# Kernel optimization log

Hardware: AMD Instinct MI355X
Metric: run time of the kernel (lower is better)

Reference implementation:

```python
"""Two layers of a hybrid autoregressive decoder trunk, with parallel head groups in the Hymba style.

Inputs:
  x         (BATCH, SEQ, D_MODEL)      residual stream
  mem       (BATCH, MEM_LEN, D_MODEL)  fixed memory tokens
  positions (BATCH, SEQ) int32         absolute token positions, used for rotary
  plus per-layer parameters stacked on a leading DEPTH axis.
Output:
  (BATCH, SEQ, D_MODEL), final-RMSNorm'd trunk output.

Each layer (macaron):
  x += 1/2 * SwiGLU(RMSNorm(x))
  h = RMSNorm(x); one combined projection h @ w_in, whose columns are split into
      A: differential attention (4 heads)
      B: LongNet dilated sliding window (6 heads, branches (128,1),(512,4),(2048,16))
      C: MoBA block-sparse attention (6 heads, blocks of 256, top-3 + own block)
  The head groups are concatenated and passed through one output projection: x += concat @ w_out
  x += memory cross-attention(RMSNorm(x), RMSNorm(mem)) with 4 heads
  x += 1/2 * SwiGLU(RMSNorm(x))
final RMSNorm.
"""
import math
import jax, jax.numpy as jnp
from jax import lax

D_MODEL = 1024
BATCH = 16
SEQ = 2048
DEPTH = 2

HEAD_DIM = 64
N_HEADS = D_MODEL // HEAD_DIM
A_HEADS = 4
B_HEADS = 6
C_HEADS = N_HEADS - A_HEADS - B_HEADS
A_WIDTH = A_HEADS * HEAD_DIM
B_WIDTH = B_HEADS * HEAD_DIM
C_WIDTH = C_HEADS * HEAD_DIM
A_QK_DIM = HEAD_DIM // 2
ROPE_THETA = 500000.0
ROPE_FRACTION = 4
DILATED_BRANCHES = ((128, 1), (512, 4), (2048, 16))
DENSE_Q_BLOCK = 128
MOBA_BLOCK = 256
MOBA_TOP_K = 3
MOBA_Q_CHUNK = 16
MEM_LEN = 256
MEM_HEADS = 4
MEM_HEAD_DIM = 64
MEM_WIDTH = MEM_HEADS * MEM_HEAD_DIM
D_FF = 2816
NORM_EPS = 1e-6
NEG_INF = -1e30
POS_OFFSET_MAX = 4096


def rms_norm(x, g):
    xf = x.astype(jnp.float32)
    y = xf * lax.rsqrt(jnp.mean(xf * xf, axis=-1, keepdims=True) + NORM_EPS)
    return (y * g.astype(jnp.float32)).astype(x.dtype)


def swiglu(h, w_gate, w_up, w_down):
    return (jax.nn.silu(h @ w_gate) * (h @ w_up)) @ w_down


def rotary_tables(positions, rot_dim):
    inv_freq = ROPE_THETA ** (-jnp.arange(0, rot_dim, 2, dtype=jnp.float32) / rot_dim)
    ang = positions.astype(jnp.float32)[..., None] * inv_freq
    return jnp.cos(ang), jnp.sin(ang)


def apply_partial_rotary(x, cos, sin):
    r = 2 * cos.shape[-1]
    c = cos[:, :, None, :].astype(x.dtype)
    s = sin[:, :, None, :].astype(x.dtype)
    x1, x2, xp = x[..., : r // 2], x[..., r // 2: r], x[..., r:]
    return jnp.concatenate([x1 * c - x2 * s, x2 * c + x1 * s, xp], axis=-1)


def differential_attention(q, k, v, lam, subln_g, lam_init):
    """q, k: (B,S,H,2*dq) = [map1 | map2]; v: (B,S,H,dv). Dense causal, swept over query blocks."""
    S = q.shape[1]
    dq = q.shape[-1] // 2
    scale = dq ** -0.5
    q1, q2 = q[..., :dq] * scale, q[..., dq:] * scale
    k1, k2 = k[..., :dq], k[..., dq:]
    outs = []
    for i in range(S // DENSE_Q_BLOCK):
        q_lo, q_hi = i * DENSE_Q_BLOCK, (i + 1) * DENSE_Q_BLOCK
        mask = jnp.arange(q_hi)[None, :] <= jnp.arange(q_lo, q_hi)[:, None]
        s1 = jnp.einsum('bqhd,bkhd->bhqk', q1[:, q_lo:q_hi], k1[:, :q_hi]).astype(jnp.float32)
        s2 = jnp.einsum('bqhd,bkhd->bhqk', q2[:, q_lo:q_hi], k2[:, :q_hi]).astype(jnp.float32)
        p1 = jax.nn.softmax(jnp.where(mask, s1, NEG_INF), axis=-1)
        p2 = jax.nn.softmax(jnp.where(mask, s2, NEG_INF), axis=-1)
        a = (p1 - lam * p2).astype(v.dtype)
        outs.append(jnp.einsum('bhqk,bkhd->bqhd', a, v[:, :q_hi]))
    o = jnp.concatenate(outs, axis=1)
    return rms_norm(o, subln_g) * (1.0 - lam_init)


def dilated_branch(q, k, v, window, dilation):
    """Causal dilated window: query t attends t, t-d, ..., t-window (keys gathered by stride d).
    q,k,v: (B,S,H,dh) -> out (B,S,H,dh), log softmax denominator (B,S,H)."""
    B_, S, H, dh = q.shape
    L = S // dilation
    span = window // dilation
    Lp = -(-L // span) * span
    nb = Lp // span

    def to_sub(t):
        t = t.reshape(B_, L, dilation, H, dh).transpose(0, 2, 3, 1, 4)
        t = jnp.pad(t, ((0, 0), (0, 0), (0, 0), (0, Lp - L), (0, 0)))
        return t.reshape(B_, dilation, H, nb, span, dh)

    qb = to_sub(q) * dh ** -0.5
    kb, vb = to_sub(k), to_sub(v)
    prev = lambda t: jnp.pad(t, ((0, 0), (0, 0), (0, 0), (1, 0), (0, 0), (0, 0)))[:, :, :, :-1]
    kk = jnp.concatenate([prev(kb), kb], axis=4)
    vv = jnp.concatenate([prev(vb), vb], axis=4)
    s = jnp.einsum('brhnqd,brhnkd->brhnqk', qb, kk).astype(jnp.float32)
    qi = jnp.arange(span)[:, None] + span
    ki = jnp.arange(2 * span)[None, :]
    rel = qi - ki
    band = (rel >= 0) & (rel <= span)
    has_prev = (jnp.arange(nb) > 0)[:, None, None] | (ki >= span)[None]
    s = jnp.where(band[None] & has_prev, s, NEG_INF)
    lse = jax.nn.logsumexp(s, axis=-1)
    p = jnp.exp(s - lse[..., None]).astype(v.dtype)
    o = jnp.einsum('brhnqk,brhnkd->brhnqd', p, vv)
    o = o.reshape(B_, dilation, H, Lp, dh)[:, :, :, :L].transpose(0, 3, 1, 2, 4).reshape(B_, S, H, dh)
    lse = lse.reshape(B_, dilation, H, Lp)[..., :L].transpose(0, 3, 1, 2).reshape(B_, S, H)
    return o, lse


def dilated_attention(q, k, v):
    """LongNet mixture of dilations: branches merged with weights s_i / sum_j s_j (softmax denominators)."""
    outs, lses = [], []
    for window, dilation in DILATED_BRANCHES:
        o, lse = dilated_branch(q, k, v, window, dilation)
        outs.append(o)
        lses.append(lse)
    w = jax.nn.softmax(jnp.stack(lses, axis=0), axis=0)
    o = jnp.einsum('nbsh,nbshd->bshd', w, jnp.stack(outs, axis=0).astype(jnp.float32))
    return o.astype(q.dtype)


def moba_attention(q, k, v):
    """MoBA: each query takes its own block (causal) plus top-min(3, #past) fully-past blocks
    scored by q . mean_block(k); selected blocks' keys/values are gathered. q,k,v: (B,S,H,dh)."""
    B_, S, H, dh = q.shape
    nblk = -(-S // MOBA_BLOCK)
    Sp = nblk * MOBA_BLOCK

    def prep(t):
        return jnp.pad(t, ((0, 0), (0, Sp - S), (0, 0), (0, 0))).transpose(0, 2, 1, 3)

    qh = prep(q) * dh ** -0.5
    kh, vh = prep(k), prep(v)
    qb = qh.reshape(B_, H, nblk, MOBA_BLOCK, dh)
    kb = kh.reshape(B_, H, nblk, MOBA_BLOCK, dh)
    vb = vh.reshape(B_, H, nblk, MOBA_BLOCK, dh)

    s_own = jnp.einsum('bhnqd,bhnkd->bhnqk', qb, kb).astype(jnp.float32)
    causal = jnp.tril(jnp.ones((MOBA_BLOCK, MOBA_BLOCK), dtype=bool))
    s_own = jnp.where(causal, s_own, NEG_INF)
    lse_own = jax.nn.logsumexp(s_own, axis=-1)
    o_own = jnp.einsum('bhnqk,bhnkd->bhnqd', jnp.exp(s_own - lse_own[..., None]).astype(v.dtype), vb)
    o_own = o_own.reshape(B_, H, Sp, dh)
    lse_own = lse_own.reshape(B_, H, Sp)

    k_mean = jnp.mean(kb.astype(jnp.float32), axis=3)
    gate = jnp.einsum('bhsd,bhnd->bhsn', qh.astype(jnp.float32), k_mean)
    q_blk = jnp.arange(Sp) // MOBA_BLOCK
    is_past = jnp.arange(nblk)[None, :] < q_blk[:, None]
    gate = jnp.where(is_past, gate, -jnp.inf)
    n_sel = min(MOBA_TOP_K, nblk)
    _, sel = lax.top_k(gate, n_sel)
    sel_ok = sel < q_blk[:, None]

    n_chunks = Sp // MOBA_Q_CHUNK

    def chunks(t):
        return jnp.moveaxis(t.reshape(B_, H, n_chunks, MOBA_Q_CHUNK, *t.shape[3:]), 2, 0)

    bi = jnp.arange(B_)[:, None, None, None]
    hi = jnp.arange(H)[None, :, None, None]

    def attend_selected(args):
        qc, sc, okc = args
        kg = kb[bi, hi, sc]
        vg = vb[bi, hi, sc]
        s = jnp.einsum('bhqd,bhqnkd->bhqnk', qc, kg).astype(jnp.float32)
        s = jnp.where(okc[..., None], s, NEG_INF).reshape(B_, H, MOBA_Q_CHUNK, n_sel * MOBA_BLOCK)
        lse = jax.nn.logsumexp(s, axis=-1)
        p = jnp.exp(s - lse[..., None]).reshape(B_, H, MOBA_Q_CHUNK, n_sel, MOBA_BLOCK)
        o = jnp.einsum('bhqnk,bhqnkd->bhqd', p.astype(vg.dtype), vg)
        return o, lse

    o_sel, lse_sel = lax.map(attend_selected, (chunks(qh), chunks(sel), chunks(sel_ok)))
    o_sel = jnp.moveaxis(o_sel, 0, 2).reshape(B_, H, Sp, dh)
    lse_sel = jnp.moveaxis(lse_sel, 0, 2).reshape(B_, H, Sp)

    m = jnp.maximum(lse_own, lse_sel)
    w_own = jnp.exp(lse_own - m)[..., None]
    w_sel = jnp.exp(lse_sel - m)[..., None]
    o = (w_own * o_own.astype(jnp.float32) + w_sel * o_sel.astype(jnp.float32)) / (w_own + w_sel)
    return o.astype(q.dtype).transpose(0, 2, 1, 3)[:, :S]


def memory_cross_attention(h, m, w_q, w_kv, w_o):
    B_, S, _ = h.shape
    M = m.shape[1]
    q = (h @ w_q).reshape(B_, S, MEM_HEADS, MEM_HEAD_DIM) * MEM_HEAD_DIM ** -0.5
    kv = (m @ w_kv).reshape(B_, M, 2, MEM_HEADS, MEM_HEAD_DIM)
    k, v = kv[:, :, 0], kv[:, :, 1]
    s = jnp.einsum('bshd,bmhd->bhsm', q, k).astype(jnp.float32)
    p = jax.nn.softmax(s, axis=-1).astype(v.dtype)
    o = jnp.einsum('bhsm,bmhd->bshd', p, v).reshape(B_, S, MEM_WIDTH)
    return o @ w_o


def setup_inputs(seed: int = 0) -> dict:
    key = jax.random.key(seed)
    ks = iter(jax.random.split(key, 40))
    L, D, F = DEPTH, D_MODEL, D_FF

    def nrm(shape, fan_in):
        return jax.random.normal(next(ks), shape, jnp.float32) * fan_in ** -0.5

    def gain(shape):
        return 1.0 + 0.01 * jax.random.normal(next(ks), shape, jnp.float32)

    x = jax.random.normal(next(ks), (BATCH, SEQ, D), jnp.float32)
    mem = jax.random.normal(next(ks), (BATCH, MEM_LEN, D), jnp.float32)
    positions = (jnp.arange(SEQ, dtype=jnp.int32)[None, :]
                 + jax.random.randint(next(ks), (BATCH, 1), 0, POS_OFFSET_MAX, dtype=jnp.int32))
    return {
        "x": x,
        "mem": mem,
        "positions": positions,
        "ffn1_norm": gain((L, D)),
        "ffn1_w_gate": nrm((L, D, F), D),
        "ffn1_w_up": nrm((L, D, F), D),
        "ffn1_w_down": nrm((L, F, D), F),
        "mix_norm": gain((L, D)),
        "w_in": nrm((L, D, 3 * D), D),
        "w_out": nrm((L, D, D), D),
        "diff_lambda_q1": 0.1 * jax.random.normal(next(ks), (L, A_QK_DIM), jnp.float32),
        "diff_lambda_k1": 0.1 * jax.random.normal(next(ks), (L, A_QK_DIM), jnp.float32),
        "diff_lambda_q2": 0.1 * jax.random.normal(next(ks), (L, A_QK_DIM), jnp.float32),
        "diff_lambda_k2": 0.1 * jax.random.normal(next(ks), (L, A_QK_DIM), jnp.float32),
        "diff_subln": gain((L, HEAD_DIM)),
        "memq_norm": gain((L, D)),
        "memkv_norm": gain((L, D)),
        "mem_w_q": nrm((L, D, MEM_WIDTH), D),
        "mem_w_kv": nrm((L, D, 2 * MEM_WIDTH), D),
        "mem_w_o": nrm((L, MEM_WIDTH, D), MEM_WIDTH),
        "ffn2_norm": gain((L, D)),
        "ffn2_w_gate": nrm((L, D, F), D),
        "ffn2_w_up": nrm((L, D, F), D),
        "ffn2_w_down": nrm((L, F, D), F),
        "final_norm": gain((D,)),
    }


def reference(x, mem, positions, ffn1_norm, ffn1_w_gate, ffn1_w_up, ffn1_w_down, mix_norm, w_in, w_out,
              diff_lambda_q1, diff_lambda_k1, diff_lambda_q2, diff_lambda_k2, diff_subln,
              memq_norm, memkv_norm, mem_w_q, mem_w_kv, mem_w_o,
              ffn2_norm, ffn2_w_gate, ffn2_w_up, ffn2_w_down, final_norm):
    B_, S, D = x.shape
    cos_a, sin_a = rotary_tables(positions, A_QK_DIM // ROPE_FRACTION)
    cos_h, sin_h = rotary_tables(positions, HEAD_DIM // ROPE_FRACTION)
    widths = (A_WIDTH, A_WIDTH, A_WIDTH, B_WIDTH, B_WIDTH, B_WIDTH, C_WIDTH, C_WIDTH, C_WIDTH)
    split_at = [sum(widths[:i + 1]) for i in range(len(widths) - 1)]

    for l in range(DEPTH):
        lam_init = 0.8 - 0.6 * math.exp(-0.3 * l)

        x = x + 0.5 * swiglu(rms_norm(x, ffn1_norm[l]), ffn1_w_gate[l], ffn1_w_up[l], ffn1_w_down[l])

        h = rms_norm(x, mix_norm[l])
        qa, ka, va, qb, kb, vb, qc, kc, vc = jnp.split(h @ w_in[l], split_at, axis=-1)

        qa = apply_partial_rotary(qa.reshape(B_, S, 2 * A_HEADS, A_QK_DIM), cos_a, sin_a).reshape(B_, S, A_HEADS, HEAD_DIM)
        ka = apply_partial_rotary(ka.reshape(B_, S, 2 * A_HEADS, A_QK_DIM), cos_a, sin_a).reshape(B_, S, A_HEADS, HEAD_DIM)
        va = va.reshape(B_, S, A_HEADS, HEAD_DIM)
        lam = (jnp.exp(jnp.sum(diff_lambda_q1[l].astype(jnp.float32) * diff_lambda_k1[l].astype(jnp.float32)))
               - jnp.exp(jnp.sum(diff_lambda_q2[l].astype(jnp.float32) * diff_lambda_k2[l].astype(jnp.float32)))
               + lam_init)
        o_a = differential_attention(qa, ka, va, lam, diff_subln[l], lam_init)

        qb = apply_partial_rotary(qb.reshape(B_, S, B_HEADS, HEAD_DIM), cos_h, sin_h)
        kb = apply_partial_rotary(kb.reshape(B_, S, B_HEADS, HEAD_DIM), cos_h, sin_h)
        o_b = dilated_attention(qb, kb, vb.reshape(B_, S, B_HEADS, HEAD_DIM))

        qc = apply_partial_rotary(qc.reshape(B_, S, C_HEADS, HEAD_DIM), cos_h, sin_h)
        kc = apply_partial_rotary(kc.reshape(B_, S, C_HEADS, HEAD_DIM), cos_h, sin_h)
        o_c = moba_attention(qc, kc, vc.reshape(B_, S, C_HEADS, HEAD_DIM))

        mixed = jnp.concatenate([o_a.reshape(B_, S, A_WIDTH), o_b.reshape(B_, S, B_WIDTH),
                                 o_c.reshape(B_, S, C_WIDTH)], axis=-1)
        x = x + mixed @ w_out[l]

        x = x + memory_cross_attention(rms_norm(x, memq_norm[l]), rms_norm(mem, memkv_norm[l]),
                                       mem_w_q[l], mem_w_kv[l], mem_w_o[l])

        x = x + 0.5 * swiglu(rms_norm(x, ffn2_norm[l]), ffn2_w_gate[l], ffn2_w_up[l], ffn2_w_down[l])

    return rms_norm(x, final_norm)
```

## Files before the change

kernel.hip:

```cpp
#include <hip/hip_runtime.h>
#include <hip/hip_cooperative_groups.h>
#include <cstdio>
#include <cstdint>
namespace cg = cooperative_groups;

#define DI __device__ __forceinline__
#define LAS __attribute__((address_space(3)))
typedef unsigned short bf16_t;
typedef short bf16x8 __attribute__((ext_vector_type(8)));
typedef short s16x4 __attribute__((ext_vector_type(4)));
typedef float f32x4 __attribute__((ext_vector_type(4)));
typedef float f32x2 __attribute__((ext_vector_type(2)));
typedef float f32x16 __attribute__((ext_vector_type(16)));
typedef unsigned u32x4 __attribute__((ext_vector_type(4)));
typedef unsigned u32x2 __attribute__((ext_vector_type(2)));
typedef __bf16 bf2_t __attribute__((ext_vector_type(2)));

constexpr int BATCH = 16, SEQ = 2048, D = 1024, MTOK = BATCH * SEQ, FF = 2816, MEMLEN = 256, MROWS = BATCH * MEMLEN, NQKV = 3072;
constexpr int COL_QA = 0, COL_KA = 256, COL_VA = 512, COL_QB = 768, COL_KB = 1152, COL_VB = 1536, COL_QC = 1920, COL_KC = 2304, COL_VC = 2688;
constexpr float EPS = 1e-6f;
constexpr float LOG2E = 1.4426950408889634f;

constexpr size_t MiB = 1u << 20;
constexpr size_t WS_MISC = 0;
constexpr size_t WS_COSH = 1 * MiB, WS_SINH = 2 * MiB, WS_COSA = 3 * MiB, WS_SINA = 3 * MiB + 512 * 1024;
constexpr size_t WS_W = 4 * MiB;
constexpr size_t WS_H = 48 * MiB;
constexpr size_t WS_LSE = 120 * MiB;
constexpr size_t WS_BIG = 123 * MiB;
constexpr size_t WS_MIXED = 315 * MiB;
constexpr size_t WS_VT = 379 * MiB;
constexpr size_t WS_END = 491 * MiB;
constexpr size_t W_GU1 = 0, W_DN1 = W_GU1 + (size_t)2 * FF * D, W_GU2 = W_DN1 + (size_t)D * FF, W_DN2 = W_GU2 + (size_t)2 * FF * D,
                 W_IN = W_DN2 + (size_t)D * FF, W_OUT = W_IN + (size_t)NQKV * D, W_MQ = W_OUT + (size_t)D * D, W_MKV = W_MQ + (size_t)256 * D,
                 W_MO = W_MKV + (size_t)512 * D, W_ENDE = W_MO + (size_t)D * 256;
static_assert(W_ENDE * 2 <= 44 * MiB, "weights fit");
constexpr size_t BIG_MEMN = 0, BIG_KVM = 8 * MiB, BIG_VTM = 12 * MiB, BIG_QM = 16 * MiB, BIG_OM = 32 * MiB;

DI unsigned pk2(float a, float b) { f32x2 v = {a, b}; bf2_t r = __builtin_convertvector(v, bf2_t); return __builtin_bit_cast(unsigned, r); }
DI float bf2f(short s) { return __uint_as_float(((unsigned)(unsigned short)s) << 16); }
DI float bfu2f(bf16_t s) { return __uint_as_float(((unsigned)s) << 16); }
DI bf16_t f2bf(float f) { return (bf16_t)(pk2(f, 0.f) & 0xffffu); }
DI float wave_sum(float v) {
#pragma unroll
    for (int o = 1; o < 64; o <<= 1) v += __shfl_xor(v, o);
    return v;
}

namespace pg8 {
constexpr int BM = 256, BK = 64, HALF = 128, HTB = HALF * BK * 2, STAGE_BYTES = 8 * HTB, NXCD = 8, WGM = 8;
DI int lds_byte(int r, int c) { const int st = (r >> 4) * 2 + (c >> 5), rr = r & 15, cc = c & 31, ob = rr * 64 + cc * 2; return st * 1024 + (ob ^ (((ob >> 9) & 1) << 5)); }
DI void stage_rc(int b, int& R, int& C) { const int st = b / 1024, sb = b % 1024, swz = sb ^ (((sb >> 9) & 1) << 5); R = (st >> 1) * 16 + swz / 64; C = (st & 1) * 32 + (swz % 64) / 2; }
DI int perm32(int rho) { const int n = rho >> 4, i = rho & 15; return 8 * (i >> 2) + 4 * n + (i & 3); }
struct Unit { int pm, pn; };
struct Gemm { const bf16_t* A; const bf16_t* Bt; int M, N, K; };
struct StaticOrder {
    int nM, nN, nwg, G, c;
    DI void init(int M, int N, int G_, int c_) { nM = M / BM; nN = N / BM; nwg = nM * nN; G = G_; c = c_; }
    DI bool next(int i, Unit& u) const {
        const long L = (long)i * G + c; if (L >= nwg) return false;
        int wgid = (int)L; { const int q = nwg / NXCD, r = nwg % NXCD, xcd = wgid % NXCD, off = wgid / NXCD; wgid = (xcd < r ? xcd * (q + 1) : r * (q + 1) + (xcd - r) * q) + off; }
        const int nig = WGM * nN, gid = wgid / nig, fm = gid * WGM, gsz = (nM - fm) < WGM ? (nM - fm) : WGM;
        u.pm = fm + ((wgid % nig) % gsz); u.pn = (wgid % nig) / gsz; return true;
    }
};
DI unsigned cvt_pk_bf16(float lo, float hi) { unsigned r; asm volatile("v_cvt_pk_bf16_f32 %0, %1, %2" : "=v"(r) : "v"(lo), "v"(hi)); return r; }

struct EpiStore {
    static constexpr bool PERM = true;
    bf16_t* O; int ldc;
    DI void operator()(const f32x4 (&acc)[2][2][4][2], const Unit& u, int wr, int wc, int fr, int fq) const {
        const int row0 = u.pm * BM + wr * 64 + fr, col0 = u.pn * BM + wc * 32 + 8 * fq;
#pragma unroll
        for (int ai = 0; ai < 2; ++ai)
#pragma unroll
            for (int m = 0; m < 4; ++m) { bf16_t* rowp = O + (size_t)(row0 + ai * HALF + m * 16) * ldc + col0;
#pragma unroll
                for (int bj = 0; bj < 2; ++bj) { const f32x4 v0 = acc[ai][bj][m][0], v1 = acc[ai][bj][m][1];
                    u32x4 w; w.x = cvt_pk_bf16(v0[0], v0[1]); w.y = cvt_pk_bf16(v0[2], v0[3]); w.z = cvt_pk_bf16(v1[0], v1[1]); w.w = cvt_pk_bf16(v1[2], v1[3]);
                    *(u32x4*)(rowp + bj * HALF) = w; } }
    }
};
DI float silu_mul(float g, float u) { const float e = __builtin_amdgcn_exp2f(-g * LOG2E); return g * __builtin_amdgcn_rcpf(1.0f + e) * u; }
struct EpiSwiglu {
    static constexpr bool PERM = true;
    bf16_t* O;
    DI void operator()(const f32x4 (&acc)[2][2][4][2], const Unit& u, int wr, int wc, int fr, int fq) const {
        const int row0 = u.pm * BM + wr * 64 + fr, col0 = u.pn * 128 + wc * 16 + 4 * fq;
#pragma unroll
        for (int ai = 0; ai < 2; ++ai)
#pragma unroll
            for (int m = 0; m < 4; ++m) { bf16_t* rowp = O + (size_t)(row0 + ai * HALF + m * 16) * FF + col0;
#pragma unroll
                for (int bj = 0; bj < 2; ++bj) { const f32x4 g = acc[ai][bj][m][0], up = acc[ai][bj][m][1];
                    u32x2 w; w.x = cvt_pk_bf16(silu_mul(g[0], up[0]), silu_mul(g[1], up[1])); w.y = cvt_pk_bf16(silu_mul(g[2], up[2]), silu_mul(g[3], up[3]));
                    *(u32x2*)(rowp + bj * 64) = w; } }
    }
};
struct EpiResid {
    static constexpr bool PERM = true;
    const float* xin; float* xout; float scale;
    DI void operator()(const f32x4 (&acc)[2][2][4][2], const Unit& u, int wr, int wc, int fr, int fq) const {
        const int row0 = u.pm * BM + wr * 64 + fr, col0 = u.pn * BM + wc * 32 + 8 * fq;
#pragma unroll
        for (int ai = 0; ai < 2; ++ai)
#pragma unroll
            for (int m = 0; m < 4; ++m) { const size_t off = (size_t)(row0 + ai * HALF + m * 16) * D + col0;
#pragma unroll
                for (int bj = 0; bj < 2; ++bj)
#pragma unroll
                    for (int n = 0; n < 2; ++n) { const size_t o = off + bj * HALF + 4 * n; const f32x4 xv = *(const f32x4*)(xin + o);
                        *(f32x4*)(xout + o) = xv + acc[ai][bj][m][n] * scale; } }
    }
};

template <class Epi, class Sched>
DI void gemm_phase(LAS unsigned char* lds, const Gemm g, const Sched& S, const Epi& E, const int tid) {
    const int wid = __builtin_amdgcn_readfirstlane(tid >> 6), lane = tid & 63, wr = wid >> 2, wc = wid & 3, fr = lane & 15, fq = lane >> 4;
    const int K = g.K, nt = K / BK;
    unsigned voffA[2], voffB[2];
#pragma unroll
    for (int i = 0; i < 2; ++i) { int R, C; stage_rc(tid * 16 + i * 8192, R, C); const int Rb = Epi::PERM ? ((R & ~31) + perm32(R & 31)) : R;
        voffA[i] = (unsigned)(R * K + C) * 2u; voffB[i] = (unsigned)(Rb * K + C) * 2u; }
    const size_t kstep = (size_t)(BK * 2);
    const size_t hstep = (size_t)HALF * K * 2;
    const size_t tstep = 2 * hstep;
    const unsigned ldsw = (unsigned)wid * 1024u;
    const int aoff = lds_byte(wr * 64 + fr, fq * 8), boff = lds_byte(wc * 32 + fr, fq * 8);
#define PG8_SA(b, h) (((b) * 2 + (h)) * HTB)
#define PG8_SB(b, h) ((4 + (b) * 2 + (h)) * HTB)
#define PG8_STAGE(bufoff, gbase, voff) do { _Pragma("unroll") for (int _i = 0; _i < 2; ++_i) \
        __builtin_amdgcn_global_load_lds((const unsigned*)((const char*)(gbase) + (voff)[_i]), (LAS unsigned*)(lds + (bufoff) + ldsw + _i * 8192), 16, 0, 0); } while (0)
#define PG8_LDA(dst, b, h) do { _Pragma("unroll") for (int m = 0; m < 4; ++m) _Pragma("unroll") for (int k = 0; k < 2; ++k) dst[m][k] = *(const LAS bf16x8*)(lds + PG8_SA(b, h) + aoff + m * 2048 + k * 1024); } while (0)
#define PG8_LDB(dst, b, h) do { _Pragma("unroll") for (int n = 0; n < 2; ++n) _Pragma("unroll") for (int k = 0; k < 2; ++k) dst[n][k] = *(const LAS bf16x8*)(lds + PG8_SB(b, h) + boff + n * 2048 + k * 1024); } while (0)
#define PG8_MMA(ai, bj, At, Bt) do { __builtin_amdgcn_s_setprio(1); _Pragma("unroll") for (int m = 0; m < 4; ++m) _Pragma("unroll") for (int n = 0; n < 2; ++n) _Pragma("unroll") for (int k = 0; k < 2; ++k) \
        acc[ai][bj][m][n] = __builtin_amdgcn_mfma_f32_16x16x32_bf16(Bt[n][k], At[m][k], acc[ai][bj][m][n], 0, 0, 0); __builtin_amdgcn_s_setprio(0); } while (0)
#define PG8_WAIT_V(n) asm volatile("s_waitcnt vmcnt(" #n ")" ::: "memory")
#define PG8_WAIT_L(n) asm volatile("s_waitcnt lgkmcnt(" #n ")" ::: "memory")
#define PG8_BAR __builtin_amdgcn_s_barrier()
#define PG8_SCHED __builtin_amdgcn_sched_barrier(0)
    Unit cur, nxt; int ui = 0;
    if (!S.next(0, cur)) return;
    f32x4 acc[2][2][4][2];
#pragma unroll
    for (int a = 0; a < 2; ++a)
#pragma unroll
        for (int b = 0; b < 2; ++b)
#pragma unroll
            for (int m = 0; m < 4; ++m)
#pragma unroll
                for (int n = 0; n < 2; ++n) acc[a][b][m][n] = (f32x4){0.f, 0.f, 0.f, 0.f};
    bf16x8 At[4][2], B0[2][2], B1[2][2];
    const char* cA = (const char*)g.A + (size_t)cur.pm * tstep; const char* cB = (const char*)g.Bt + (size_t)cur.pn * tstep;
    PG8_STAGE(PG8_SB(0, 0), cB, voffB); PG8_STAGE(PG8_SB(0, 1), cB + hstep, voffB); PG8_STAGE(PG8_SA(0, 0), cA, voffA); PG8_STAGE(PG8_SA(0, 1), cA + hstep, voffA);
    if (wr == 1) PG8_BAR;
    PG8_WAIT_V(2); PG8_BAR;
    PG8_STAGE(PG8_SB(1, 0), cB + kstep, voffB); PG8_STAGE(PG8_SA(1, 0), cA + kstep, voffA); PG8_STAGE(PG8_SB(1, 1), cB + hstep + kstep, voffB);
    PG8_WAIT_V(6); PG8_BAR;
    for (;;) {
        const bool has_next = S.next(ui + 1, nxt);
        const char* nA = has_next ? (const char*)g.A + (size_t)nxt.pm * tstep : cA; const char* nB = has_next ? (const char*)g.Bt + (size_t)nxt.pn * tstep : cB;
        for (int t = 0; t < nt; t += 2) {
            const bool last = (t == nt - 2);
            const char* a1 = cA + (size_t)(t + 1) * kstep;
            const char* a2 = last ? nA : cA + (size_t)(t + 2) * kstep; const char* b2 = last ? nB : cB + (size_t)(t + 2) * kstep;
            const char* a3 = a2 + kstep; const char* b3 = b2 + kstep;
            PG8_LDB(B0, 0, 0); PG8_LDB(B1, 0, 1); PG8_SCHED; PG8_LDA(At, 0, 0); PG8_STAGE(PG8_SA(1, 1), a1 + hstep, voffA);
            PG8_WAIT_V(8); PG8_WAIT_L(0); PG8_BAR; PG8_MMA(0, 0, At, B0); PG8_MMA(0, 1, At, B1); PG8_BAR; PG8_SCHED;
            PG8_LDA(At, 0, 1); PG8_STAGE(PG8_SB(0, 0), b2, voffB); PG8_STAGE(PG8_SB(0, 1), b2 + hstep, voffB); PG8_STAGE(PG8_SA(0, 0), a2, voffA);
            PG8_WAIT_V(8); PG8_WAIT_L(0); PG8_BAR; PG8_MMA(1, 0, At, B0); PG8_MMA(1, 1, At, B1); PG8_BAR; PG8_SCHED;
            PG8_LDB(B0, 1, 0); PG8_LDB(B1, 1, 1); PG8_SCHED; PG8_LDA(At, 1, 0); PG8_STAGE(PG8_SA(0, 1), a2 + hstep, voffA);
            PG8_WAIT_V(8); PG8_WAIT_L(0); PG8_BAR; PG8_MMA(0, 0, At, B0); PG8_MMA(0, 1, At, B1); PG8_BAR; PG8_SCHED;
            PG8_LDA(At, 1, 1); PG8_STAGE(PG8_SB(1, 0), b3, voffB); PG8_STAGE(PG8_SB(1, 1), b3 + hstep, voffB); PG8_STAGE(PG8_SA(1, 0), a3, voffA);
            PG8_WAIT_V(8); PG8_WAIT_L(0); PG8_BAR; PG8_MMA(1, 0, At, B0); PG8_MMA(1, 1, At, B1); PG8_BAR; PG8_SCHED;
        }
        if (wr == 0) PG8_BAR;
        E(acc, cur, wr, wc, fr, fq);
        if (!has_next) break;
#pragma unroll
        for (int a = 0; a < 2; ++a)
#pragma unroll
            for (int b = 0; b < 2; ++b)
#pragma unroll
                for (int m = 0; m < 4; ++m)
#pragma unroll
                    for (int n = 0; n < 2; ++n) acc[a][b][m][n] = (f32x4){0.f, 0.f, 0.f, 0.f};
        cur = nxt; cA = nA; cB = nB; ++ui;
        if (wr == 1) PG8_BAR;
    }
    PG8_WAIT_V(0);
    PG8_BAR;
#undef PG8_SA
#undef PG8_SB
#undef PG8_STAGE
#undef PG8_LDA
#undef PG8_LDB
#undef PG8_MMA
#undef PG8_WAIT_V
#undef PG8_WAIT_L
#undef PG8_BAR
#undef PG8_SCHED
}
}

struct Params { const float* in[25]; float* out; unsigned char* ws; int lo, hi; };

struct Ctx {
    const Params* p; int l; int tid, lane, wave, gw, ngw, G, bid;
    LAS unsigned char* lds;
};

DI void transpose_item(const float* W, int K, int N, bf16_t* WT, int sh, int add, LAS float* scr, int item, int lane) {
    const int nblk = N / 32, kb = item / nblk, nb = item % nblk, k0 = 64 * kb, n0 = 32 * nb;
#pragma unroll 8
    for (int i = 0; i < 32; ++i) { const int kk = 2 * i + (lane >> 5); scr[kk * 33 + (lane & 31)] = W[(size_t)(k0 + kk) * N + n0 + (lane & 31)]; }
    asm volatile("s_waitcnt lgkmcnt(0)" ::: "memory");
    const int c = lane & 7;
#pragma unroll
    for (int j = 0; j < 4; ++j) { const int n = (lane >> 3) + 8 * j; const LAS float* s = scr + (8 * c) * 33 + n;
        u32x4 o; o.x = pk2(s[0 * 33], s[1 * 33]); o.y = pk2(s[2 * 33], s[3 * 33]); o.z = pk2(s[4 * 33], s[5 * 33]); o.w = pk2(s[6 * 33], s[7 * 33]);
        const int nn = n0 + n; const int row = ((nn >> 2) << sh) + (nn & 3) + add;
        *(u32x4*)(WT + (size_t)row * K + k0 + 8 * c) = o; }
    asm volatile("s_waitcnt lgkmcnt(0)" ::: "memory");
}

DI void norm_row_bf16(const float* xrow, const float* g, bf16_t* orow, int lane) {
    const f32x4* xr = (const f32x4*)xrow + lane; const f32x4* gr = (const f32x4*)g + lane;
    f32x4 v[4]; float s = 0.f;
#pragma unroll
    for (int j = 0; j < 4; ++j) { v[j] = xr[64 * j]; s += (v[j].x * v[j].x + v[j].y * v[j].y) + (v[j].z * v[j].z + v[j].w * v[j].w); }
    const float rstd = 1.0f / sqrtf(wave_sum(s) * (1.f / D) + EPS);
    u32x2* o8 = (u32x2*)orow + lane;
#pragma unroll
    for (int j = 0; j < 4; ++j) { const f32x4 gv = gr[64 * j]; u32x2 w; w.x = pk2(v[j].x * rstd * gv.x, v[j].y * rstd * gv.y); w.y = pk2(v[j].z * rstd * gv.z, v[j].w * rstd * gv.w); o8[64 * j] = w; }
}
DI void norm_row_f32(const float* xrow, const float* g, float* orow, int lane) {
    const f32x4* xr = (const f32x4*)xrow + lane; const f32x4* gr = (const f32x4*)g + lane;
    f32x4 v[4]; float s = 0.f;
#pragma unroll
    for (int j = 0; j < 4; ++j) { v[j] = xr[64 * j]; s += (v[j].x * v[j].x + v[j].y * v[j].y) + (v[j].z * v[j].z + v[j].w * v[j].w); }
    const float rstd = 1.0f / sqrtf(wave_sum(s) * (1.f / D) + EPS);
    f32x4* o = (f32x4*)orow + lane;
#pragma unroll
    for (int j = 0; j < 4; ++j) { const f32x4 gv = gr[64 * j]; o[64 * j] = v[j] * rstd * gv; }
}
DI void norm_phase(const Ctx& c, const float* x, const float* g, bf16_t* H, int rows) {
    for (int m = c.gw; m < rows; m += c.ngw) norm_row_bf16(x + (size_t)m * D, g, H + (size_t)m * D, c.lane);
}

DI void vt_item(const bf16_t* src  , int pitch, bf16_t* dst  , int dst_ld, int t0, int d, int L, LAS bf16_t* tile, int lane) {
#pragma unroll 8
    for (int t = 0; t < 64; ++t) tile[lane * 66 + t] = src[(size_t)t * pitch + lane];
    asm volatile("s_waitcnt lgkmcnt(0)" ::: "memory");
    const int pos = t0 + lane; const int idx = (pos % d) * L + pos / d;
#pragma unroll 8
    for (int dd = 0; dd < 64; ++dd) dst[(size_t)dd * dst_ld + idx] = tile[dd * 66 + lane];
    asm volatile("s_waitcnt lgkmcnt(0)" ::: "memory");
}

#define MFMA32(a, b, c) __builtin_amdgcn_mfma_f32_32x32x16_bf16((a), (b), (c), 0, 0, 0)
DI int crow(int i, int h) { return (i & 3) + 8 * (i >> 2) + 4 * h; }
DI f32x16 zero16() { f32x16 z;
#pragma unroll
    for (int i = 0; i < 16; ++i) z[i] = 0.f; return z; }
template <int KS> DI f32x16 qk_block(const bf16_t* krow, const bf16x8 (&qf)[KS]) {
    f32x16 st = zero16();
#pragma unroll
    for (int s = 0; s < KS; ++s) { const bf16x8 kf = *(const bf16x8*)(krow + 16 * s); st = MFMA32(kf, qf[s], st); }
    return st;
}
DI void load_vf(bf16x8 (&vf)[2][2], const bf16_t* vt, int LD) {
#pragma unroll
    for (int db = 0; db < 2; ++db)
#pragma unroll
        for (int s = 0; s < 2; ++s) { const bf16_t* p = vt + (size_t)db * 32 * LD + 16 * s; const s16x4 a = *(const s16x4*)p; const s16x4 b = *(const s16x4*)(p + 8);
            vf[db][s] = __builtin_shufflevector(a, b, 0, 1, 2, 3, 4, 5, 6, 7); }
}
DI void softmax_pv(f32x16 st, float& m, float& l, f32x16& oa, f32x16& ob, float c, int kidx0, int lo, int hi, int h, const bf16x8 (&vf)[2][2]) {
    float mx = m;
#pragma unroll
    for (int i = 0; i < 16; ++i) { const int kid = kidx0 + crow(i, h); float v = st[i] * c; v = (kid >= lo && kid <= hi) ? v : -1e30f; st[i] = v; mx = fmaxf(mx, v); }
    mx = fmaxf(mx, __shfl_xor(mx, 32));
    const float alpha = __builtin_amdgcn_exp2f(m - mx);
    m = mx;
    float rs = 0.f;
#pragma unroll
    for (int i = 0; i < 16; ++i) { const float p = __builtin_amdgcn_exp2f(st[i] - mx); st[i] = p; rs += p; }
    rs += __shfl_xor(rs, 32);
    l = l * alpha + rs;
#pragma unroll
    for (int i = 0; i < 16; ++i) { oa[i] *= alpha; ob[i] *= alpha; }
#pragma unroll
    for (int s = 0; s < 2; ++s) {
        u32x4 pw; pw.x = pk2(st[8 * s], st[8 * s + 1]); pw.y = pk2(st[8 * s + 2], st[8 * s + 3]); pw.z = pk2(st[8 * s + 4], st[8 * s + 5]); pw.w = pk2(st[8 * s + 6], st[8 * s + 7]);
        const bf16x8 pb = __builtin_bit_cast(bf16x8, pw);
        oa = MFMA32(vf[0][s], pb, oa); ob = MFMA32(vf[1][s], pb, ob);
    }
}
DI void store_o(bf16_t* orow, const f32x16& oa, const f32x16& ob, float sc, int h) {
#pragma unroll
    for (int g4 = 0; g4 < 4; ++g4) {
        u32x2 w; w.x = pk2(oa[4 * g4] * sc, oa[4 * g4 + 1] * sc); w.y = pk2(oa[4 * g4 + 2] * sc, oa[4 * g4 + 3] * sc);
        *(u32x2*)(orow + 8 * g4 + 4 * h) = w;
        u32x2 w2; w2.x = pk2(ob[4 * g4] * sc, ob[4 * g4 + 1] * sc); w2.y = pk2(ob[4 * g4 + 2] * sc, ob[4 * g4 + 3] * sc);
        *(u32x2*)(orow + 32 + 8 * g4 + 4 * h) = w2;
    }
}
constexpr int BIGI = 1 << 29;

DI void attn_A_item(const Ctx& c, int b, int hd, int qt, float lam, float lam_init, const float* subln) {
    const int lane = c.lane, r = lane & 31, h = lane >> 5;
    const bf16_t* QKV = (const bf16_t*)(c.p->ws + WS_BIG);
    const size_t tok_q = (size_t)b * SEQ + qt * 32 + r;
    const bf16_t* qrow = QKV + tok_q * NQKV + COL_QA + hd * 64 + 8 * h;
    bf16x8 qf1[2], qf2[2];
#pragma unroll
    for (int s = 0; s < 2; ++s) { qf1[s] = *(const bf16x8*)(qrow + 16 * s); qf2[s] = *(const bf16x8*)(qrow + 32 + 16 * s); }
    const bf16_t* kbase = QKV + ((size_t)b * SEQ + r) * NQKV + COL_KA + hd * 64 + 8 * h;
    const bf16_t* vt = (const bf16_t*)(c.p->ws + WS_VT) + ((size_t)(hd * 16 + b) * 64 + r) * SEQ + 4 * h;
    float m1 = -1e30f, l1 = 0.f, m2 = -1e30f, l2 = 0.f;
    f32x16 o1a = zero16(), o1b = zero16(), o2a = zero16(), o2b = zero16();
    const float sc = 0.17677669529663687f * LOG2E;
    const int qidx = qt * 32 + r;
    for (int kb = 0; kb <= qt; ++kb) {
        const int kidx0 = kb * 32;
        const bf16_t* krow = kbase + (size_t)kidx0 * NQKV;
        bf16x8 vf[2][2]; load_vf(vf, vt + kidx0, SEQ);
        const f32x16 st1 = qk_block<2>(krow, qf1);
        const f32x16 st2 = qk_block<2>(krow + 32, qf2);
        softmax_pv(st1, m1, l1, o1a, o1b, sc, kidx0, -BIGI, qidx, h, vf);
        softmax_pv(st2, m2, l2, o2a, o2b, sc, kidx0, -BIGI, qidx, h, vf);
    }
    const float i1 = 1.0f / l1, i2 = lam / l2;
    float ss = 0.f;
#pragma unroll
    for (int i = 0; i < 16; ++i) { o1a[i] = o1a[i] * i1 - o2a[i] * i2; o1b[i] = o1b[i] * i1 - o2b[i] * i2; ss += o1a[i] * o1a[i] + o1b[i] * o1b[i]; }
    ss += __shfl_xor(ss, 32);
    const float rn = (1.0f / sqrtf(ss * (1.f / 64.f) + EPS)) * (1.0f - lam_init);
#pragma unroll
    for (int i = 0; i < 16; ++i) { const int dm = crow(i, h); o1a[i] *= subln[dm]; o1b[i] *= subln[32 + dm]; }
    bf16_t* orow = (bf16_t*)(c.p->ws + WS_MIXED) + tok_q * D + hd * 64;
    store_o(orow, o1a, o1b, rn, h);
}

DI void attn_B_item(const Ctx& c, int br, int b, int hd, int tile) {
    const int lane = c.lane, r = lane & 31, h = lane >> 5;
    const int dsh = 2 * br, d = 1 << dsh, L = SEQ >> dsh, tpr = L >> 5;
    const int rr = tile / tpr, mt = tile % tpr, m0 = mt * 32, mq = m0 + r;
    const bf16_t* QKV = (const bf16_t*)(c.p->ws + WS_BIG);
    const size_t tok_q = (size_t)b * SEQ + mq * d + rr;
    const bf16_t* qrow = QKV + tok_q * NQKV + COL_QB + hd * 64 + 8 * h;
    bf16x8 qf[4];
#pragma unroll
    for (int s = 0; s < 4; ++s) qf[s] = *(const bf16x8*)(qrow + 16 * s);
    const bf16_t* kbase = QKV + ((size_t)b * SEQ + rr + (size_t)r * d) * NQKV + COL_KB + hd * 64 + 8 * h;
    const bf16_t* vt = (const bf16_t*)(c.p->ws + WS_VT) + ((size_t)((10 + hd * 3 + br) * 16 + b) * 64 + r) * SEQ + rr * L + 4 * h;
    float m = -1e30f, l = 0.f; f32x16 oa = zero16(), ob = zero16();
    const float sc = 0.125f * LOG2E;
    int kstart = m0 - 128; if (kstart < 0) kstart = 0;
    for (int kidx0 = kstart; kidx0 <= m0; kidx0 += 32) {
        const bf16_t* krow = kbase + (size_t)kidx0 * d * NQKV;
        bf16x8 vf[2][2]; load_vf(vf, vt + kidx0, SEQ);
        const f32x16 st = qk_block<4>(krow, qf);
        softmax_pv(st, m, l, oa, ob, sc, kidx0, mq - 128, mq, h, vf);
    }
    bf16_t* orow = (bf16_t*)(c.p->ws + WS_H) + ((size_t)br * MTOK + tok_q) * 384 + hd * 64;
    store_o(orow, oa, ob, 1.0f / l, h);
    if (h == 0) ((float*)(c.p->ws + WS_LSE))[((size_t)br * MTOK + tok_q) * 6 + hd] = m + __builtin_amdgcn_logf(l);
}

DI void attn_C_item(const Ctx& c, int b, int hd, int qt) {
    const int lane = c.lane, r = lane & 31, h = lane >> 5;
    const int qb = qt >> 3;
    const bf16_t* QKV = (const bf16_t*)(c.p->ws + WS_BIG);
    const size_t tok_q = (size_t)b * SEQ + qt * 32 + r;
    const bf16_t* qrow = QKV + tok_q * NQKV + COL_QC + hd * 64 + 8 * h;
    bf16x8 qf[4];
#pragma unroll
    for (int s = 0; s < 4; ++s) qf[s] = *(const bf16x8*)(qrow + 16 * s);
    const float* km = (const float*)(c.p->ws + WS_MISC + 4096) + (size_t)(b * 6 + hd) * 8 * 64 + 8 * h;
    float g[7];
#pragma unroll
    for (int n = 0; n < 7; ++n) {
        float dot = 0.f;
        if (n < qb) {
#pragma unroll
            for (int s = 0; s < 4; ++s)
#pragma unroll
                for (int j = 0; j < 8; ++j) dot += bf2f(qf[s][j]) * km[n * 64 + 16 * s + j];
        }
        dot += __shfl_xor(dot, 32);
        g[n] = (n < qb) ? dot : -__builtin_inff();
    }
    unsigned selmask = 0;
#pragma unroll
    for (int n = 0; n < 7; ++n) {
        int cnt = 0;
#pragma unroll
        for (int n2 = 0; n2 < 7; ++n2) if (n2 != n) cnt += (g[n2] > g[n] || (g[n2] == g[n] && n2 < n)) ? 1 : 0;
        if (n < qb && cnt < 3) selmask |= 1u << n;
    }
    const bf16_t* kbase = QKV + ((size_t)b * SEQ + r) * NQKV + COL_KC + hd * 64 + 8 * h;
    const bf16_t* vt = (const bf16_t*)(c.p->ws + WS_VT) + ((size_t)((4 + hd) * 16 + b) * 64 + r) * SEQ + 4 * h;
    float m = -1e30f, l = 0.f; f32x16 oa = zero16(), ob = zero16();
    const float sc = 0.125f * LOG2E;
    const int qidx = qt * 32 + r;
    for (int kb = qb * 8; kb <= qt; ++kb) {
        const int kidx0 = kb * 32;
        bf16x8 vf[2][2]; load_vf(vf, vt + kidx0, SEQ);
        const f32x16 st = qk_block<4>(kbase + (size_t)kidx0 * NQKV, qf);
        softmax_pv(st, m, l, oa, ob, sc, kidx0, -BIGI, qidx, h, vf);
    }
    for (int n = 0; n < qb; ++n) {
        const int mysel = (selmask >> n) & 1;
        if (__ballot(mysel) == 0ull) continue;
        const int lo = mysel ? -BIGI : BIGI, hi = mysel ? BIGI : -BIGI;
        for (int kb = n * 8; kb < n * 8 + 8; ++kb) {
            const int kidx0 = kb * 32;
            bf16x8 vf[2][2]; load_vf(vf, vt + kidx0, SEQ);
            const f32x16 st = qk_block<4>(kbase + (size_t)kidx0 * NQKV, qf);
            softmax_pv(st, m, l, oa, ob, sc, kidx0, lo, hi, h, vf);
        }
    }
    bf16_t* orow = (bf16_t*)(c.p->ws + WS_MIXED) + tok_q * D + 640 + hd * 64;
    store_o(orow, oa, ob, 1.0f / l, h);
}

DI void attn_M_item(const Ctx& c, int b, int hd, int qt) {
    const int lane = c.lane, r = lane & 31, h = lane >> 5;
    const unsigned char* big = c.p->ws + WS_BIG;
    const size_t tok_q = (size_t)b * SEQ + qt * 32 + r;
    const bf16_t* qrow = (const bf16_t*)(big + BIG_QM) + tok_q * 256 + hd * 64 + 8 * h;
    bf16x8 qf[4];
#pragma unroll
    for (int s = 0; s < 4; ++s) qf[s] = *(const bf16x8*)(qrow + 16 * s);
    const bf16_t* kbase = (const bf16_t*)(big + BIG_KVM) + ((size_t)b * MEMLEN + r) * 512 + hd * 64 + 8 * h;
    const bf16_t* vt = (const bf16_t*)(big + BIG_VTM) + ((size_t)(b * 4 + hd) * 64 + r) * MEMLEN + 4 * h;
    float m = -1e30f, l = 0.f; f32x16 oa = zero16(), ob = zero16();
    const float sc = 0.125f * LOG2E;
    for (int kb = 0; kb < 8; ++kb) {
        const int kidx0 = kb * 32;
        bf16x8 vf[2][2]; load_vf(vf, vt + kidx0, MEMLEN);
        const f32x16 st = qk_block<4>(kbase + (size_t)kidx0 * 512, qf);
        softmax_pv(st, m, l, oa, ob, sc, kidx0, -BIGI, BIGI, h, vf);
    }
    bf16_t* orow = (bf16_t*)(big + BIG_OM) + tok_q * 256 + hd * 64;
    store_o(orow, oa, ob, 1.0f / l, h);
}

constexpr int PH_CONV = 0, PH_GU1 = 1, PH_DN1 = 2, PH_NMIX = 3, PH_WIN = 4, PH_POST = 5, PH_ATT = 6, PH_MERGE = 7, PH_WOUT = 8, PH_NMQ = 9, PH_MQ = 10, PH_MATT = 11,
              PH_MO = 12, PH_NF2 = 13, PH_GU2 = 14, PH_DN2 = 15, PH_PER_LAYER = 16, PH_FINAL = 2 * PH_PER_LAYER, PH_TOTAL = PH_FINAL + 1;

DI float lam_init_of(int l) { return l == 0 ? 0.2f : 0.8f - 0.6f * 0.7408182206817179f; }

DI void phase_conv(const Ctx& c) {
    const Params& P = *c.p; const int l = c.l;
    bf16_t* Wb = (bf16_t*)(P.ws + WS_W);
    LAS float* scr = (LAS float*)(c.lds + c.wave * 8448);
    constexpr int I_G = (D / 64) * (FF / 32), I_D = (FF / 64) * (D / 32), I_IN = (D / 64) * (NQKV / 32), I_OUT = (D / 64) * (D / 32), I_MQ = (D / 64) * (256 / 32),
                  I_MKV = (D / 64) * (512 / 32), I_MO = (256 / 64) * (D / 32);
    constexpr int NITEMS = 4 * I_G + 2 * I_D + I_IN + I_OUT + I_MQ + I_MKV + I_MO;
    for (int it = c.gw; it < NITEMS; it += c.ngw) {
        int r = it;
        if (r < I_G) { transpose_item(P.in[4] + (size_t)l * D * FF, D, FF, Wb + W_GU1, 3, 0, scr, r, c.lane); continue; } r -= I_G;
        if (r < I_G) { transpose_item(P.in[5] + (size_t)l * D * FF, D, FF, Wb + W_GU1, 3, 4, scr, r, c.lane); continue; } r -= I_G;
        if (r < I_D) { transpose_item(P.in[6] + (size_t)l * D * FF, FF, D, Wb + W_DN1, 2, 0, scr, r, c.lane); continue; } r -= I_D;
        if (r < I_G) { transpose_item(P.in[21] + (size_t)l * D * FF, D, FF, Wb + W_GU2, 3, 0, scr, r, c.lane); continue; } r -= I_G;
        if (r < I_G) { transpose_item(P.in[22] + (size_t)l * D * FF, D, FF, Wb + W_GU2, 3, 4, scr, r, c.lane); continue; } r -= I_G;
        if (r < I_D) { transpose_item(P.in[23] + (size_t)l * D * FF, FF, D, Wb + W_DN2, 2, 0, scr, r, c.lane); continue; } r -= I_D;
        if (r < I_IN) { transpose_item(P.in[8] + (size_t)l * D * NQKV, D, NQKV, Wb + W_IN, 2, 0, scr, r, c.lane); continue; } r -= I_IN;
        if (r < I_OUT) { transpose_item(P.in[9] + (size_t)l * D * D, D, D, Wb + W_OUT, 2, 0, scr, r, c.lane); continue; } r -= I_OUT;
        if (r < I_MQ) { transpose_item(P.in[17] + (size_t)l * D * 256, D, 256, Wb + W_MQ, 2, 0, scr, r, c.lane); continue; } r -= I_MQ;
        if (r < I_MKV) { transpose_item(P.in[18] + (size_t)l * D * 512, D, 512, Wb + W_MKV, 2, 0, scr, r, c.lane); continue; } r -= I_MKV;
        transpose_item(P.in[19] + (size_t)l * 256 * D, 256, D, Wb + W_MO, 2, 0, scr, r, c.lane);
    }
    const float* xs = (l == 0) ? P.in[0] : P.out;
    norm_phase(c, xs, P.in[3] + (size_t)l * D, (bf16_t*)(P.ws + WS_H), MTOK);
    if (l == 0) {
        const int* pos = (const int*)P.in[2];
        float* cosH = (float*)(P.ws + WS_COSH); float* sinH = (float*)(P.ws + WS_SINH); float* cosA = (float*)(P.ws + WS_COSA); float* sinA = (float*)(P.ws + WS_SINA);
        const int gt = c.bid * 512 + c.tid, ngt = c.G * 512;
        for (int i = gt; i < MTOK * 8; i += ngt) { const int t = i >> 3, f = i & 7; const float invf = powf(500000.0f, -(float)(2 * f) / 16.0f); const float ang = (float)pos[t] * invf;
            float sn, cs; sincosf(ang, &sn, &cs); cosH[i] = cs; sinH[i] = sn; }
        for (int i = gt; i < MTOK * 4; i += ngt) { const int t = i >> 2, f = i & 3; const float invf = powf(500000.0f, -(float)(2 * f) / 8.0f); const float ang = (float)pos[t] * invf;
            float sn, cs; sincosf(ang, &sn, &cs); cosA[i] = cs; sinA[i] = sn; }
        if (c.bid == 0 && c.wave == 0) {
            unsigned* cnt = (unsigned*)(P.ws + WS_MISC);
            cnt[c.lane] = 0u;
            float* lamp = (float*)(P.ws + WS_MISC + 256);
            for (int ll = 0; ll < 2; ++ll) {
                float a = 0.f, bsum = 0.f;
                if (c.lane < 32) { a = P.in[10][ll * 32 + c.lane] * P.in[11][ll * 32 + c.lane]; bsum = P.in[12][ll * 32 + c.lane] * P.in[13][ll * 32 + c.lane]; }
                a = wave_sum(a); bsum = wave_sum(bsum);
                if (c.lane == 0) lamp[ll] = expf(a) - expf(bsum) + lam_init_of(ll);
            }
        }
    }
}

DI void rot_item(const Ctx& c, int item) {
    const Params& P = *c.p; const int lane = c.lane;
    const int g = item >> 7, tb = item & 127, tok0 = tb * 256;
    int col0; bool typeA = false; int kc_head = -1;
    if (g < 8) { col0 = g * 64; typeA = true; }
    else if (g < 14) col0 = COL_QB + (g - 8) * 64;
    else if (g < 20) col0 = COL_KB + (g - 14) * 64;
    else if (g < 26) col0 = COL_QC + (g - 20) * 64;
    else { col0 = COL_KC + (g - 26) * 64; kc_head = g - 26; }
    bf16_t* base = (bf16_t*)(P.ws + WS_BIG) + (size_t)tok0 * NQKV + col0 + lane;
    const float* cosT = (const float*)(P.ws + (typeA ? WS_COSA : WS_COSH)); const float* sinT = (const float*)(P.ws + (typeA ? WS_SINA : WS_SINH));
    const int nf = typeA ? 4 : 8;
    const int dl = typeA ? (lane & 31) : lane;
    const bool rot = dl < 2 * nf, first = dl < nf;
    const int fi = dl & (nf - 1);
    float sum = 0.f;
#pragma unroll 4
    for (int t = 0; t < 256; ++t) {
        const float own = bfu2f(base[(size_t)t * NQKV]);
        const float par = __shfl_xor(own, nf);
        float v = own;
        if (rot) { const float cs = cosT[(size_t)(tok0 + t) * nf + fi], sn = sinT[(size_t)(tok0 + t) * nf + fi];
            v = first ? (own * cs - par * sn) : (own * cs + par * sn);
            base[(size_t)t * NQKV] = f2bf(v); }
        sum += v;
    }
    if (kc_head >= 0) { const int b = tb >> 3, n = tb & 7; ((float*)(P.ws + WS_MISC + 4096))[((size_t)(b * 6 + kc_head) * 8 + n) * 64 + lane] = sum * (1.0f / 256.0f); }
}

DI void phase_post(const Ctx& c) {
    const Params& P = *c.p;
    constexpr int N_ROT = 32 * 128, N_VT = 28 * 16 * 32;
    LAS bf16_t* tile = (LAS bf16_t*)(c.lds + c.wave * 8448);
    const bf16_t* QKV = (const bf16_t*)(P.ws + WS_BIG);
    for (int it = c.gw; it < N_ROT + N_VT; it += c.ngw) {
        if (it < N_ROT) { rot_item(c, it); continue; }
        const int v = it - N_ROT; const int slot = v / 512, rem = v % 512, b = rem >> 5, t0 = (rem & 31) * 64;
        int col, d = 1;
        if (slot < 4) col = COL_VA + slot * 64; else if (slot < 10) col = COL_VC + (slot - 4) * 64; else { const int hb = (slot - 10) / 3, br = (slot - 10) % 3; col = COL_VB + hb * 64; d = 1 << (2 * br); }
        vt_item(QKV + ((size_t)b * SEQ + t0) * NQKV + col, NQKV, (bf16_t*)(P.ws + WS_VT) + (size_t)(slot * 16 + b) * 64 * SEQ, SEQ, t0, d, SEQ / d, tile, c.lane);
    }
}

DI void phase_att(const Ctx& c) {
    const Params& P = *c.p; const int l = c.l;
    unsigned* cnt = (unsigned*)(P.ws + WS_MISC) + l;
    const float lam = ((const float*)(P.ws + WS_MISC + 256))[l];
    const float lam_init = lam_init_of(l);
    const float* subln = P.in[14] + l * 64;
    constexpr int N1 = 64 * 160, N2 = 3 * 16 * 6 * 64;
    for (;;) {
        int it = 0;
        if (c.lane == 0) it = (int)atomicAdd(cnt, 1u);
        it = __builtin_amdgcn_readfirstlane(it);
        if (it >= N1 + N2) break;
        if (it < N1) {
            const int qt = 63 - it / 160, sub = it % 160;
            if (sub < 64) attn_A_item(c, sub >> 2, sub & 3, qt, lam, lam_init, subln);
            else { const int s2 = sub - 64; attn_C_item(c, s2 / 6, s2 % 6, qt); }
        } else {
            const int v = it - N1; const int tile = v & 63, rest = v >> 6; const int hd = rest % 6, r2 = rest / 6, b = r2 & 15, br = r2 >> 4;
            attn_B_item(c, br, b, hd, tile);
        }
    }
}

DI void phase_merge(const Ctx& c) {
    const Params& P = *c.p; const int l = c.l;
    const bf16_t* part = (const bf16_t*)(P.ws + WS_H); const float* lse = (const float*)(P.ws + WS_LSE); bf16_t* mixed = (bf16_t*)(P.ws + WS_MIXED);
    const int gt = c.bid * 512 + c.tid, ngt = c.G * 512;
    for (int i = gt; i < MTOK * 48; i += ngt) {
        const int tok = i / 48, rem = i % 48, hd = rem >> 3, g8 = rem & 7;
        const float l0 = lse[(size_t)tok * 6 + hd], l1 = lse[((size_t)MTOK + tok) * 6 + hd], l2 = lse[((size_t)2 * MTOK + tok) * 6 + hd];
        const float mx = fmaxf(l0, fmaxf(l1, l2));
        float w0 = __builtin_amdgcn_exp2f(l0 - mx), w1 = __builtin_amdgcn_exp2f(l1 - mx), w2 = __builtin_amdgcn_exp2f(l2 - mx);
        const float inv = 1.0f / (w0 + w1 + w2); w0 *= inv; w1 *= inv; w2 *= inv;
        const bf16x8 p0 = *(const bf16x8*)(part + (size_t)tok * 384 + hd * 64 + g8 * 8);
        const bf16x8 p1 = *(const bf16x8*)(part + ((size_t)MTOK + tok) * 384 + hd * 64 + g8 * 8);
        const bf16x8 p2 = *(const bf16x8*)(part + ((size_t)2 * MTOK + tok) * 384 + hd * 64 + g8 * 8);
        float o[8];
#pragma unroll
        for (int j = 0; j < 8; ++j) o[j] = w0 * bf2f(p0[j]) + w1 * bf2f(p1[j]) + w2 * bf2f(p2[j]);
        u32x4 w; w.x = pk2(o[0], o[1]); w.y = pk2(o[2], o[3]); w.z = pk2(o[4], o[5]); w.w = pk2(o[6], o[7]);
        *(u32x4*)(mixed + (size_t)tok * D + 256 + hd * 64 + g8 * 8) = w;
    }
    norm_phase(c, P.in[1], P.in[16] + (size_t)l * D, (bf16_t*)(P.ws + WS_BIG + BIG_MEMN), MROWS);
}

template <class Epi> DI void run_gemm(const Ctx& c, const bf16_t* A, const bf16_t* Bt, int M, int N, int K, const Epi& E, int off = 0) {
    pg8::Gemm g{A, Bt, M, N, K}; pg8::StaticOrder S; S.init(M, N, c.G, (c.bid + c.G - off) % c.G);
    pg8::gemm_phase<Epi, pg8::StaticOrder>(c.lds, g, S, E, c.tid);
}

__global__ void __launch_bounds__(512, 2) mega(Params P) {
    extern __shared__ __attribute__((aligned(16))) unsigned char lds_raw[];
    cg::grid_group grid = cg::this_grid();
    for (int ph = P.lo; ph < P.hi; ++ph) {
        if (ph != P.lo) grid.sync();
        int tid_l = threadIdx.x; asm volatile("" : "+v"(tid_l));
        unsigned long long wsu = (unsigned long long)P.ws; asm volatile("" : "+s"(wsu));
        unsigned char* ws = (unsigned char*)wsu;
        Ctx c; c.p = &P; c.tid = tid_l; c.lane = c.tid & 63; c.wave = __builtin_amdgcn_readfirstlane(c.tid >> 6);
        c.G = gridDim.x; c.bid = blockIdx.x; c.gw = c.bid * 8 + c.wave; c.ngw = c.G * 8; c.lds = (LAS unsigned char*)lds_raw;
        bf16_t* Wb = (bf16_t*)(ws + WS_W); bf16_t* H = (bf16_t*)(ws + WS_H); bf16_t* ACT = (bf16_t*)(ws + WS_BIG); bf16_t* MIXED = (bf16_t*)(ws + WS_MIXED);
        if (ph == PH_FINAL) {
            for (int m = c.gw; m < MTOK; m += c.ngw) norm_row_f32(P.out + (size_t)m * D, P.in[24], P.out + (size_t)m * D, c.lane);
            continue;
        }
        const int l = ph / PH_PER_LAYER, q = ph % PH_PER_LAYER; c.l = l;
        switch (q) {
        case PH_CONV: phase_conv(c); break;
        case PH_GU1: { pg8::EpiSwiglu E{ACT}; run_gemm(c, H, Wb + W_GU1, MTOK, 2 * FF, D, E); } break;
        case PH_DN1: { pg8::EpiResid E{(l == 0) ? P.in[0] : P.out, P.out, 0.5f}; run_gemm(c, ACT, Wb + W_DN1, MTOK, D, FF, E); } break;
        case PH_NMIX: norm_phase(c, P.out, P.in[7] + (size_t)l * D, H, MTOK); break;
        case PH_WIN: { pg8::EpiStore E{ACT, NQKV}; run_gemm(c, H, Wb + W_IN, MTOK, NQKV, D, E); } break;
        case PH_POST: phase_post(c); break;
        case PH_ATT: phase_att(c); break;
        case PH_MERGE: phase_merge(c); break;
        case PH_WOUT: { pg8::EpiResid E{P.out, P.out, 1.0f}; run_gemm(c, MIXED, Wb + W_OUT, MTOK, D, D, E);
                        pg8::EpiStore E2{(bf16_t*)(ws + WS_BIG + BIG_KVM), 512}; run_gemm(c, (const bf16_t*)(ws + WS_BIG + BIG_MEMN), Wb + W_MKV, MROWS, 512, D, E2); } break;
        case PH_NMQ: {
            norm_phase(c, P.out, P.in[15] + (size_t)l * D, H, MTOK);
            LAS bf16_t* tile = (LAS bf16_t*)(c.lds + c.wave * 8448);
            for (int it = c.gw; it < 256; it += c.ngw) { const int b = it >> 4, hd = (it >> 2) & 3, t0 = (it & 3) * 64;
                vt_item((const bf16_t*)(ws + WS_BIG + BIG_KVM) + ((size_t)b * MEMLEN + t0) * 512 + 256 + hd * 64, 512,
                        (bf16_t*)(ws + WS_BIG + BIG_VTM) + (size_t)(b * 4 + hd) * 64 * MEMLEN, MEMLEN, t0, 1, MEMLEN, tile, c.lane); }
        } break;
        case PH_MQ: { pg8::EpiStore E{(bf16_t*)(ws + WS_BIG + BIG_QM), 256}; run_gemm(c, H, Wb + W_MQ, MTOK, 256, D, E); } break;
        case PH_MATT: for (int it = c.gw; it < 16 * 4 * 64; it += c.ngw) attn_M_item(c, it >> 8, (it >> 6) & 3, it & 63); break;
        case PH_MO: { pg8::EpiResid E{P.out, P.out, 1.0f}; run_gemm(c, (const bf16_t*)(ws + WS_BIG + BIG_OM), Wb + W_MO, MTOK, D, 256, E); } break;
        case PH_NF2: norm_phase(c, P.out, P.in[20] + (size_t)l * D, H, MTOK); break;
        case PH_GU2: { pg8::EpiSwiglu E{ACT}; run_gemm(c, H, Wb + W_GU2, MTOK, 2 * FF, D, E); } break;
        case PH_DN2: { pg8::EpiResid E{P.out, P.out, 0.5f}; run_gemm(c, ACT, Wb + W_DN2, MTOK, D, FF, E); } break;
        default: break;
        }
    }
}

constexpr int LDS_BYTES = 135168;

extern "C" void kernel_launch(void* const* d_in, const int* in_sizes, int n_in, void* d_out, int out_size, void* d_ws, size_t ws_size, hipStream_t stream) {
    static int grid = 0;
    if (grid == 0) {
        if (n_in != 25 || out_size != MTOK * D || ws_size < WS_END) { fprintf(stderr, "kernel_launch: unexpected shapes (n_in %d out %d ws %zu)\n", n_in, out_size, ws_size); grid = -1; return; }
        int dev = 0, cus = 0, per_cu = 0;
        hipGetDevice(&dev);
        hipDeviceGetAttribute(&cus, hipDeviceAttributeMultiprocessorCount, dev);
        if (hipFuncSetAttribute((const void*)mega, hipFuncAttributeMaxDynamicSharedMemorySize, LDS_BYTES) != hipSuccess) { fprintf(stderr, "kernel_launch: hipFuncSetAttribute failed\n"); grid = -1; return; }
        if (hipOccupancyMaxActiveBlocksPerMultiprocessor(&per_cu, (const void*)mega, 512, LDS_BYTES) != hipSuccess || per_cu < 1) { fprintf(stderr, "kernel_launch: occupancy query gave %d\n", per_cu); per_cu = 1; }
        (void)hipGetLastError();
        grid = cus * per_cu;
    }
    if (grid < 0) return;
    Params p{};
    for (int i = 0; i < 25; ++i) p.in[i] = (const float*)d_in[i];
    p.out = (float*)d_out; p.ws = (unsigned char*)d_ws;
#ifdef MK_PER_PHASE
    for (int ph = 0; ph < PH_TOTAL; ++ph) { p.lo = ph; p.hi = ph + 1; hipLaunchKernelGGL(mega, dim3(grid), dim3(512), LDS_BYTES, stream, p); }
#else
    p.lo = 0; p.hi = PH_TOTAL;
    void* args[] = {&p};
    hipError_t e = hipLaunchCooperativeKernel((const void*)mega, dim3(grid), dim3(512), args, LDS_BYTES, stream);
    if (e != hipSuccess) fprintf(stderr, "cooperative launch failed: %s (grid %d)\n", hipGetErrorString(e), grid);
#endif
}
```

Before: 6.934 ms.

## Fold RMSNorm into GEMM epilogues, prefetch K fragments, vectorize V transposes

```diff
diff --git a/kernel.hip b/kernel.hip
--- a/kernel.hip
+++ b/kernel.hip
@@ -23,6 +23,7 @@
 
 constexpr size_t MiB = 1u << 20;
 constexpr size_t WS_MISC = 0;
+constexpr size_t WS_SSQ = 47 * MiB;
 constexpr size_t WS_COSH = 1 * MiB, WS_SINH = 2 * MiB, WS_COSA = 3 * MiB, WS_SINA = 3 * MiB + 512 * 1024;
 constexpr size_t WS_W = 4 * MiB;
 constexpr size_t WS_H = 48 * MiB;
@@ -34,7 +35,7 @@
 constexpr size_t W_GU1 = 0, W_DN1 = W_GU1 + (size_t)2 * FF * D, W_GU2 = W_DN1 + (size_t)D * FF, W_DN2 = W_GU2 + (size_t)2 * FF * D,
                  W_IN = W_DN2 + (size_t)D * FF, W_OUT = W_IN + (size_t)NQKV * D, W_MQ = W_OUT + (size_t)D * D, W_MKV = W_MQ + (size_t)256 * D,
                  W_MO = W_MKV + (size_t)512 * D, W_ENDE = W_MO + (size_t)D * 256;
-static_assert(W_ENDE * 2 <= 44 * MiB, "weights fit");
+static_assert(W_ENDE * 2 <= 43 * MiB, "weights fit");
 constexpr size_t BIG_MEMN = 0, BIG_KVM = 8 * MiB, BIG_VTM = 12 * MiB, BIG_QM = 16 * MiB, BIG_OM = 32 * MiB;
 
 DI unsigned pk2(float a, float b) { f32x2 v = {a, b}; bf2_t r = __builtin_convertvector(v, bf2_t); return __builtin_bit_cast(unsigned, r); }
@@ -66,17 +67,18 @@
 };
 DI unsigned cvt_pk_bf16(float lo, float hi) { unsigned r; asm volatile("v_cvt_pk_bf16_f32 %0, %1, %2" : "=v"(r) : "v"(lo), "v"(hi)); return r; }
 
+DI float rstd_of(const float* ssq, int row) { return ssq ? 1.0f / sqrtf(ssq[row] * (1.f / D) + EPS) : 1.0f; }
 struct EpiStore {
     static constexpr bool PERM = true;
-    bf16_t* O; int ldc;
+    bf16_t* O; int ldc; const float* ssq;
     DI void operator()(const f32x4 (&acc)[2][2][4][2], const Unit& u, int wr, int wc, int fr, int fq) const {
         const int row0 = u.pm * BM + wr * 64 + fr, col0 = u.pn * BM + wc * 32 + 8 * fq;
 #pragma unroll
         for (int ai = 0; ai < 2; ++ai)
 #pragma unroll
-            for (int m = 0; m < 4; ++m) { bf16_t* rowp = O + (size_t)(row0 + ai * HALF + m * 16) * ldc + col0;
-#pragma unroll
-                for (int bj = 0; bj < 2; ++bj) { const f32x4 v0 = acc[ai][bj][m][0], v1 = acc[ai][bj][m][1];
+            for (int m = 0; m < 4; ++m) { bf16_t* rowp = O + (size_t)(row0 + ai * HALF + m * 16) * ldc + col0; const float rs = rstd_of(ssq, row0 + ai * HALF + m * 16);
+#pragma unroll
+                for (int bj = 0; bj < 2; ++bj) { const f32x4 v0 = acc[ai][bj][m][0] * rs, v1 = acc[ai][bj][m][1] * rs;
                     u32x4 w; w.x = cvt_pk_bf16(v0[0], v0[1]); w.y = cvt_pk_bf16(v0[2], v0[3]); w.z = cvt_pk_bf16(v1[0], v1[1]); w.w = cvt_pk_bf16(v1[2], v1[3]);
                     *(u32x4*)(rowp + bj * HALF) = w; } }
     }
@@ -84,33 +86,35 @@
 DI float silu_mul(float g, float u) { const float e = __builtin_amdgcn_exp2f(-g * LOG2E); return g * __builtin_amdgcn_rcpf(1.0f + e) * u; }
 struct EpiSwiglu {
     static constexpr bool PERM = true;
-    bf16_t* O;
+    bf16_t* O; const float* ssq;
     DI void operator()(const f32x4 (&acc)[2][2][4][2], const Unit& u, int wr, int wc, int fr, int fq) const {
         const int row0 = u.pm * BM + wr * 64 + fr, col0 = u.pn * 128 + wc * 16 + 4 * fq;
 #pragma unroll
         for (int ai = 0; ai < 2; ++ai)
 #pragma unroll
-            for (int m = 0; m < 4; ++m) { bf16_t* rowp = O + (size_t)(row0 + ai * HALF + m * 16) * FF + col0;
-#pragma unroll
-                for (int bj = 0; bj < 2; ++bj) { const f32x4 g = acc[ai][bj][m][0], up = acc[ai][bj][m][1];
+            for (int m = 0; m < 4; ++m) { bf16_t* rowp = O + (size_t)(row0 + ai * HALF + m * 16) * FF + col0; const float rs = rstd_of(ssq, row0 + ai * HALF + m * 16);
+#pragma unroll
+                for (int bj = 0; bj < 2; ++bj) { const f32x4 g = acc[ai][bj][m][0] * rs, up = acc[ai][bj][m][1] * rs;
                     u32x2 w; w.x = cvt_pk_bf16(silu_mul(g[0], up[0]), silu_mul(g[1], up[1])); w.y = cvt_pk_bf16(silu_mul(g[2], up[2]), silu_mul(g[3], up[3]));
                     *(u32x2*)(rowp + bj * 64) = w; } }
     }
 };
 struct EpiResid {
     static constexpr bool PERM = true;
-    const float* xin; float* xout; float scale;
+    const float* xin; float* xout; float scale; bf16_t* xb; float* ssq;
     DI void operator()(const f32x4 (&acc)[2][2][4][2], const Unit& u, int wr, int wc, int fr, int fq) const {
         const int row0 = u.pm * BM + wr * 64 + fr, col0 = u.pn * BM + wc * 32 + 8 * fq;
 #pragma unroll
         for (int ai = 0; ai < 2; ++ai)
 #pragma unroll
-            for (int m = 0; m < 4; ++m) { const size_t off = (size_t)(row0 + ai * HALF + m * 16) * D + col0;
-#pragma unroll
-                for (int bj = 0; bj < 2; ++bj)
-#pragma unroll
-                    for (int n = 0; n < 2; ++n) { const size_t o = off + bj * HALF + 4 * n; const f32x4 xv = *(const f32x4*)(xin + o);
-                        *(f32x4*)(xout + o) = xv + acc[ai][bj][m][n] * scale; } }
+            for (int m = 0; m < 4; ++m) { const int row = row0 + ai * HALF + m * 16; const size_t off = (size_t)row * D + col0; float sq = 0.f;
+#pragma unroll
+                for (int bj = 0; bj < 2; ++bj) { const size_t o = off + bj * HALF;
+                    const f32x4 x0 = *(const f32x4*)(xin + o) + acc[ai][bj][m][0] * scale, x1 = *(const f32x4*)(xin + o + 4) + acc[ai][bj][m][1] * scale;
+                    *(f32x4*)(xout + o) = x0; *(f32x4*)(xout + o + 4) = x1;
+                    sq += (x0[0] * x0[0] + x0[1] * x0[1]) + (x0[2] * x0[2] + x0[3] * x0[3]) + (x1[0] * x1[0] + x1[1] * x1[1]) + (x1[2] * x1[2] + x1[3] * x1[3]);
+                    if (xb) { u32x4 w; w.x = pk2(x0[0], x0[1]); w.y = pk2(x0[2], x0[3]); w.z = pk2(x1[0], x1[1]); w.w = pk2(x1[2], x1[3]); *(u32x4*)(xb + o) = w; } }
+                if (ssq) { sq += __shfl_xor(sq, 16); sq += __shfl_xor(sq, 32); if (fq == 0) atomicAdd(ssq + row, sq); } }
     }
 };
 
@@ -204,16 +208,17 @@
 }
 
 struct Params { const float* in[25]; float* out; unsigned char* ws; int lo, hi; };
+typedef const __attribute__((address_space(4))) Params CParams;
 
 struct Ctx {
-    const Params* p; int l; int tid, lane, wave, gw, ngw, G, bid;
+    CParams* p; int l; int tid, lane, wave, gw, ngw, G, bid;
     LAS unsigned char* lds;
 };
 
-DI void transpose_item(const float* W, int K, int N, bf16_t* WT, int sh, int add, LAS float* scr, int item, int lane) {
+DI void transpose_item(const float* W, int K, int N, bf16_t* WT, int sh, int add, LAS float* scr, int item, int lane, const float* gain = nullptr) {
     const int nblk = N / 32, kb = item / nblk, nb = item % nblk, k0 = 64 * kb, n0 = 32 * nb;
 #pragma unroll 8
-    for (int i = 0; i < 32; ++i) { const int kk = 2 * i + (lane >> 5); scr[kk * 33 + (lane & 31)] = W[(size_t)(k0 + kk) * N + n0 + (lane & 31)]; }
+    for (int i = 0; i < 32; ++i) { const int kk = 2 * i + (lane >> 5); const float gk = gain ? gain[k0 + kk] : 1.0f; scr[kk * 33 + (lane & 31)] = W[(size_t)(k0 + kk) * N + n0 + (lane & 31)] * gk; }
     asm volatile("s_waitcnt lgkmcnt(0)" ::: "memory");
     const int c = lane & 7;
 #pragma unroll
@@ -248,13 +253,22 @@
     for (int m = c.gw; m < rows; m += c.ngw) norm_row_bf16(x + (size_t)m * D, g, H + (size_t)m * D, c.lane);
 }
 
-DI void vt_item(const bf16_t* src  , int pitch, bf16_t* dst  , int dst_ld, int t0, int d, int L, LAS bf16_t* tile, int lane) {
-#pragma unroll 8
-    for (int t = 0; t < 64; ++t) tile[lane * 66 + t] = src[(size_t)t * pitch + lane];
+DI void vt_item(const bf16_t* src  , int pitch, bf16_t* dst  , int dst_ld, int t0, int dsh, int L, LAS bf16_t* tile, int lane) {
+    const int c8 = (lane & 7) * 8, tr = lane >> 3, d1 = (1 << dsh) - 1;
+    bf16x8 v[8];
+#pragma unroll
+    for (int i = 0; i < 8; ++i) v[i] = *(const bf16x8*)(src + (size_t)(tr + 8 * i) * pitch + c8);
+#pragma unroll
+    for (int i = 0; i < 8; ++i) { const int t = tr + 8 * i; const int cp = ((t & d1) << (6 - dsh)) + (t >> dsh);
+#pragma unroll
+        for (int j = 0; j < 8; ++j) tile[(c8 + j) * 72 + cp] = (bf16_t)v[i][j]; }
     asm volatile("s_waitcnt lgkmcnt(0)" ::: "memory");
-    const int pos = t0 + lane; const int idx = (pos % d) * L + pos / d;
-#pragma unroll 8
-    for (int dd = 0; dd < 64; ++dd) dst[(size_t)dd * dst_ld + idx] = tile[dd * 66 + lane];
+    const int seglen = 64 >> dsh;
+#pragma unroll
+    for (int i = 0; i < 8; ++i) { const int dim = tr + 8 * i; const bf16x8 w = *(const LAS bf16x8*)(tile + dim * 72 + c8);
+        bf16_t* drow = dst + (size_t)dim * dst_ld + (t0 >> dsh);
+        if (dsh < 4) { const int rr = c8 / seglen, off = c8 % seglen; *(bf16x8*)(drow + (size_t)rr * L + off) = w; }
+        else { const int rr = c8 >> 2; *(s16x4*)(drow + (size_t)rr * L) = __builtin_shufflevector(w, w, 0, 1, 2, 3); *(s16x4*)(drow + (size_t)(rr + 1) * L) = __builtin_shufflevector(w, w, 4, 5, 6, 7); } }
     asm volatile("s_waitcnt lgkmcnt(0)" ::: "memory");
 }
 
@@ -263,12 +277,17 @@
 DI f32x16 zero16() { f32x16 z;
 #pragma unroll
     for (int i = 0; i < 16; ++i) z[i] = 0.f; return z; }
-template <int KS> DI f32x16 qk_block(const bf16_t* krow, const bf16x8 (&qf)[KS]) {
+DI void load_kf(bf16x8 (&kf)[4], const bf16_t* krow) {
+#pragma unroll
+    for (int s = 0; s < 4; ++s) kf[s] = *(const bf16x8*)(krow + 16 * s);
+}
+DI f32x16 qk4(const bf16x8 (&kf)[4], const bf16x8 (&qf)[4]) {
     f32x16 st = zero16();
 #pragma unroll
-    for (int s = 0; s < KS; ++s) { const bf16x8 kf = *(const bf16x8*)(krow + 16 * s); st = MFMA32(kf, qf[s], st); }
+    for (int s = 0; s < 4; ++s) st = MFMA32(kf[s], qf[s], st);
     return st;
 }
+DI f32x16 qk2(const bf16x8& k0, const bf16x8& k1, const bf16x8& q0, const bf16x8& q1) { f32x16 st = zero16(); st = MFMA32(k0, q0, st); st = MFMA32(k1, q1, st); return st; }
 DI void load_vf(bf16x8 (&vf)[2][2], const bf16_t* vt, int LD) {
 #pragma unroll
     for (int db = 0; db < 2; ++db)
@@ -313,23 +332,26 @@
     const bf16_t* QKV = (const bf16_t*)(c.p->ws + WS_BIG);
     const size_t tok_q = (size_t)b * SEQ + qt * 32 + r;
     const bf16_t* qrow = QKV + tok_q * NQKV + COL_QA + hd * 64 + 8 * h;
-    bf16x8 qf1[2], qf2[2];
-#pragma unroll
-    for (int s = 0; s < 2; ++s) { qf1[s] = *(const bf16x8*)(qrow + 16 * s); qf2[s] = *(const bf16x8*)(qrow + 32 + 16 * s); }
+    bf16x8 qf[4];
+#pragma unroll
+    for (int s = 0; s < 4; ++s) qf[s] = *(const bf16x8*)(qrow + 16 * s);
     const bf16_t* kbase = QKV + ((size_t)b * SEQ + r) * NQKV + COL_KA + hd * 64 + 8 * h;
     const bf16_t* vt = (const bf16_t*)(c.p->ws + WS_VT) + ((size_t)(hd * 16 + b) * 64 + r) * SEQ + 4 * h;
     float m1 = -1e30f, l1 = 0.f, m2 = -1e30f, l2 = 0.f;
     f32x16 o1a = zero16(), o1b = zero16(), o2a = zero16(), o2b = zero16();
     const float sc = 0.17677669529663687f * LOG2E;
     const int qidx = qt * 32 + r;
+    bf16x8 kf[4]; load_kf(kf, kbase);
     for (int kb = 0; kb <= qt; ++kb) {
         const int kidx0 = kb * 32;
-        const bf16_t* krow = kbase + (size_t)kidx0 * NQKV;
         bf16x8 vf[2][2]; load_vf(vf, vt + kidx0, SEQ);
-        const f32x16 st1 = qk_block<2>(krow, qf1);
-        const f32x16 st2 = qk_block<2>(krow + 32, qf2);
+        bf16x8 kn[4]; load_kf(kn, kbase + (size_t)(kb < qt ? kidx0 + 32 : kidx0) * NQKV);
+        const f32x16 st1 = qk2(kf[0], kf[1], qf[0], qf[1]);
+        const f32x16 st2 = qk2(kf[2], kf[3], qf[2], qf[3]);
         softmax_pv(st1, m1, l1, o1a, o1b, sc, kidx0, -BIGI, qidx, h, vf);
         softmax_pv(st2, m2, l2, o2a, o2b, sc, kidx0, -BIGI, qidx, h, vf);
+#pragma unroll
+        for (int s = 0; s < 4; ++s) kf[s] = kn[s];
     }
     const float i1 = 1.0f / l1, i2 = lam / l2;
     float ss = 0.f;
@@ -358,11 +380,14 @@
     float m = -1e30f, l = 0.f; f32x16 oa = zero16(), ob = zero16();
     const float sc = 0.125f * LOG2E;
     int kstart = m0 - 128; if (kstart < 0) kstart = 0;
+    bf16x8 kf[4]; load_kf(kf, kbase + (size_t)kstart * d * NQKV);
     for (int kidx0 = kstart; kidx0 <= m0; kidx0 += 32) {
-        const bf16_t* krow = kbase + (size_t)kidx0 * d * NQKV;
         bf16x8 vf[2][2]; load_vf(vf, vt + kidx0, SEQ);
-        const f32x16 st = qk_block<4>(krow, qf);
+        bf16x8 kn[4]; load_kf(kn, kbase + (size_t)(kidx0 < m0 ? kidx0 + 32 : kidx0) * d * NQKV);
+        const f32x16 st = qk4(kf, qf);
         softmax_pv(st, m, l, oa, ob, sc, kidx0, mq - 128, mq, h, vf);
+#pragma unroll
+        for (int s = 0; s < 4; ++s) kf[s] = kn[s];
     }
     bf16_t* orow = (bf16_t*)(c.p->ws + WS_H) + ((size_t)br * MTOK + tok_q) * 384 + hd * 64;
     store_o(orow, oa, ob, 1.0f / l, h);
@@ -405,21 +430,29 @@
     float m = -1e30f, l = 0.f; f32x16 oa = zero16(), ob = zero16();
     const float sc = 0.125f * LOG2E;
     const int qidx = qt * 32 + r;
+    bf16x8 kf[4]; load_kf(kf, kbase + (size_t)(qb * 256) * NQKV);
     for (int kb = qb * 8; kb <= qt; ++kb) {
         const int kidx0 = kb * 32;
         bf16x8 vf[2][2]; load_vf(vf, vt + kidx0, SEQ);
-        const f32x16 st = qk_block<4>(kbase + (size_t)kidx0 * NQKV, qf);
+        bf16x8 kn[4]; load_kf(kn, kbase + (size_t)(kb < qt ? kidx0 + 32 : kidx0) * NQKV);
+        const f32x16 st = qk4(kf, qf);
         softmax_pv(st, m, l, oa, ob, sc, kidx0, -BIGI, qidx, h, vf);
+#pragma unroll
+        for (int s = 0; s < 4; ++s) kf[s] = kn[s];
     }
     for (int n = 0; n < qb; ++n) {
         const int mysel = (selmask >> n) & 1;
         if (__ballot(mysel) == 0ull) continue;
         const int lo = mysel ? -BIGI : BIGI, hi = mysel ? BIGI : -BIGI;
+        load_kf(kf, kbase + (size_t)(n * 256) * NQKV);
         for (int kb = n * 8; kb < n * 8 + 8; ++kb) {
             const int kidx0 = kb * 32;
             bf16x8 vf[2][2]; load_vf(vf, vt + kidx0, SEQ);
-            const f32x16 st = qk_block<4>(kbase + (size_t)kidx0 * NQKV, qf);
+            bf16x8 kn[4]; load_kf(kn, kbase + (size_t)(kb < n * 8 + 7 ? kidx0 + 32 : kidx0) * NQKV);
+            const f32x16 st = qk4(kf, qf);
             softmax_pv(st, m, l, oa, ob, sc, kidx0, lo, hi, h, vf);
+#pragma unroll
+            for (int s = 0; s < 4; ++s) kf[s] = kn[s];
         }
     }
     bf16_t* orow = (bf16_t*)(c.p->ws + WS_MIXED) + tok_q * D + 640 + hd * 64;
@@ -438,48 +471,60 @@
     const bf16_t* vt = (const bf16_t*)(big + BIG_VTM) + ((size_t)(b * 4 + hd) * 64 + r) * MEMLEN + 4 * h;
     float m = -1e30f, l = 0.f; f32x16 oa = zero16(), ob = zero16();
     const float sc = 0.125f * LOG2E;
+    bf16x8 kf[4]; load_kf(kf, kbase);
     for (int kb = 0; kb < 8; ++kb) {
         const int kidx0 = kb * 32;
         bf16x8 vf[2][2]; load_vf(vf, vt + kidx0, MEMLEN);
-        const f32x16 st = qk_block<4>(kbase + (size_t)kidx0 * 512, qf);
+        bf16x8 kn[4]; load_kf(kn, kbase + (size_t)(kb < 7 ? kidx0 + 32 : kidx0) * 512);
+        const f32x16 st = qk4(kf, qf);
         softmax_pv(st, m, l, oa, ob, sc, kidx0, -BIGI, BIGI, h, vf);
+#pragma unroll
+        for (int s = 0; s < 4; ++s) kf[s] = kn[s];
     }
     bf16_t* orow = (bf16_t*)(big + BIG_OM) + tok_q * 256 + hd * 64;
     store_o(orow, oa, ob, 1.0f / l, h);
 }
 
-constexpr int PH_CONV = 0, PH_GU1 = 1, PH_DN1 = 2, PH_NMIX = 3, PH_WIN = 4, PH_POST = 5, PH_ATT = 6, PH_MERGE = 7, PH_WOUT = 8, PH_NMQ = 9, PH_MQ = 10, PH_MATT = 11,
-              PH_MO = 12, PH_NF2 = 13, PH_GU2 = 14, PH_DN2 = 15, PH_PER_LAYER = 16, PH_FINAL = 2 * PH_PER_LAYER, PH_TOTAL = PH_FINAL + 1;
+constexpr int PH_CONV = 0, PH_GU1 = 1, PH_DN1 = 2, PH_WIN = 3, PH_POST = 4, PH_ATT = 5, PH_MERGE = 6, PH_WOUT = 7, PH_MQ = 8, PH_MATT = 9,
+              PH_MO = 10, PH_GU2 = 11, PH_DN2 = 12, PH_PER_LAYER = 13, PH_FINAL = 2 * PH_PER_LAYER, PH_TOTAL = PH_FINAL + 1;
 
 DI float lam_init_of(int l) { return l == 0 ? 0.2f : 0.8f - 0.6f * 0.7408182206817179f; }
+DI float* ssq_buf(unsigned char* ws, int l, int k) { return (float*)(ws + WS_SSQ) + (size_t)(l * 4 + k) * MTOK; }
 
 DI void phase_conv(const Ctx& c) {
-    const Params& P = *c.p; const int l = c.l;
+    CParams& P = *c.p; const int l = c.l;
     bf16_t* Wb = (bf16_t*)(P.ws + WS_W);
     LAS float* scr = (LAS float*)(c.lds + c.wave * 8448);
     constexpr int I_G = (D / 64) * (FF / 32), I_D = (FF / 64) * (D / 32), I_IN = (D / 64) * (NQKV / 32), I_OUT = (D / 64) * (D / 32), I_MQ = (D / 64) * (256 / 32),
                   I_MKV = (D / 64) * (512 / 32), I_MO = (256 / 64) * (D / 32);
     constexpr int NITEMS = 4 * I_G + 2 * I_D + I_IN + I_OUT + I_MQ + I_MKV + I_MO;
+    const float* g1 = P.in[3] + (size_t)l * D; const float* g2 = P.in[20] + (size_t)l * D; const float* gm = P.in[7] + (size_t)l * D; const float* gq = P.in[15] + (size_t)l * D;
     for (int it = c.gw; it < NITEMS; it += c.ngw) {
         int r = it;
-        if (r < I_G) { transpose_item(P.in[4] + (size_t)l * D * FF, D, FF, Wb + W_GU1, 3, 0, scr, r, c.lane); continue; } r -= I_G;
-        if (r < I_G) { transpose_item(P.in[5] + (size_t)l * D * FF, D, FF, Wb + W_GU1, 3, 4, scr, r, c.lane); continue; } r -= I_G;
+        if (r < I_G) { transpose_item(P.in[4] + (size_t)l * D * FF, D, FF, Wb + W_GU1, 3, 0, scr, r, c.lane, g1); continue; } r -= I_G;
+        if (r < I_G) { transpose_item(P.in[5] + (size_t)l * D * FF, D, FF, Wb + W_GU1, 3, 4, scr, r, c.lane, g1); continue; } r -= I_G;
         if (r < I_D) { transpose_item(P.in[6] + (size_t)l * D * FF, FF, D, Wb + W_DN1, 2, 0, scr, r, c.lane); continue; } r -= I_D;
-        if (r < I_G) { transpose_item(P.in[21] + (size_t)l * D * FF, D, FF, Wb + W_GU2, 3, 0, scr, r, c.lane); continue; } r -= I_G;
-        if (r < I_G) { transpose_item(P.in[22] + (size_t)l * D * FF, D, FF, Wb + W_GU2, 3, 4, scr, r, c.lane); continue; } r -= I_G;
+        if (r < I_G) { transpose_item(P.in[21] + (size_t)l * D * FF, D, FF, Wb + W_GU2, 3, 0, scr, r, c.lane, g2); continue; } r -= I_G;
+        if (r < I_G) { transpose_item(P.in[22] + (size_t)l * D * FF, D, FF, Wb + W_GU2, 3, 4, scr, r, c.lane, g2); continue; } r -= I_G;
         if (r < I_D) { transpose_item(P.in[23] + (size_t)l * D * FF, FF, D, Wb + W_DN2, 2, 0, scr, r, c.lane); continue; } r -= I_D;
-        if (r < I_IN) { transpose_item(P.in[8] + (size_t)l * D * NQKV, D, NQKV, Wb + W_IN, 2, 0, scr, r, c.lane); continue; } r -= I_IN;
+        if (r < I_IN) { transpose_item(P.in[8] + (size_t)l * D * NQKV, D, NQKV, Wb + W_IN, 2, 0, scr, r, c.lane, gm); continue; } r -= I_IN;
         if (r < I_OUT) { transpose_item(P.in[9] + (size_t)l * D * D, D, D, Wb + W_OUT, 2, 0, scr, r, c.lane); continue; } r -= I_OUT;
-        if (r < I_MQ) { transpose_item(P.in[17] + (size_t)l * D * 256, D, 256, Wb + W_MQ, 2, 0, scr, r, c.lane); continue; } r -= I_MQ;
+        if (r < I_MQ) { transpose_item(P.in[17] + (size_t)l * D * 256, D, 256, Wb + W_MQ, 2, 0, scr, r, c.lane, gq); continue; } r -= I_MQ;
         if (r < I_MKV) { transpose_item(P.in[18] + (size_t)l * D * 512, D, 512, Wb + W_MKV, 2, 0, scr, r, c.lane); continue; } r -= I_MKV;
         transpose_item(P.in[19] + (size_t)l * 256 * D, 256, D, Wb + W_MO, 2, 0, scr, r, c.lane);
     }
-    const float* xs = (l == 0) ? P.in[0] : P.out;
-    norm_phase(c, xs, P.in[3] + (size_t)l * D, (bf16_t*)(P.ws + WS_H), MTOK);
     if (l == 0) {
+        bf16_t* XB = (bf16_t*)(P.ws + WS_H); float* ssq0 = ssq_buf(P.ws, 0, 0);
+        for (int m = c.gw; m < MTOK; m += c.ngw) {
+            const f32x4* xr = (const f32x4*)(P.in[0] + (size_t)m * D) + c.lane; u32x2* o8 = (u32x2*)(XB + (size_t)m * D) + c.lane; float sq = 0.f;
+#pragma unroll
+            for (int j = 0; j < 4; ++j) { const f32x4 v = xr[64 * j]; sq += (v.x * v.x + v.y * v.y) + (v.z * v.z + v.w * v.w); u32x2 w; w.x = pk2(v.x, v.y); w.y = pk2(v.z, v.w); o8[64 * j] = w; }
+            sq = wave_sum(sq); if (c.lane == 0) ssq0[m] = sq;
+        }
+        const int gt = c.bid * 512 + c.tid, ngt = c.G * 512;
+        for (int i = gt; i < 7 * MTOK; i += ngt) ssq0[MTOK + i] = 0.f;
         const int* pos = (const int*)P.in[2];
         float* cosH = (float*)(P.ws + WS_COSH); float* sinH = (float*)(P.ws + WS_SINH); float* cosA = (float*)(P.ws + WS_COSA); float* sinA = (float*)(P.ws + WS_SINA);
-        const int gt = c.bid * 512 + c.tid, ngt = c.G * 512;
         for (int i = gt; i < MTOK * 8; i += ngt) { const int t = i >> 3, f = i & 7; const float invf = powf(500000.0f, -(float)(2 * f) / 16.0f); const float ang = (float)pos[t] * invf;
             float sn, cs; sincosf(ang, &sn, &cs); cosH[i] = cs; sinH[i] = sn; }
         for (int i = gt; i < MTOK * 4; i += ngt) { const int t = i >> 2, f = i & 3; const float invf = powf(500000.0f, -(float)(2 * f) / 8.0f); const float ang = (float)pos[t] * invf;
@@ -498,51 +543,76 @@
     }
 }
 
-DI void rot_item(const Ctx& c, int item) {
-    const Params& P = *c.p; const int lane = c.lane;
-    const int g = item >> 7, tb = item & 127, tok0 = tb * 256;
-    int col0; bool typeA = false; int kc_head = -1;
-    if (g < 8) { col0 = g * 64; typeA = true; }
-    else if (g < 14) col0 = COL_QB + (g - 8) * 64;
-    else if (g < 20) col0 = COL_KB + (g - 14) * 64;
-    else if (g < 26) col0 = COL_QC + (g - 20) * 64;
-    else { col0 = COL_KC + (g - 26) * 64; kc_head = g - 26; }
-    bf16_t* base = (bf16_t*)(P.ws + WS_BIG) + (size_t)tok0 * NQKV + col0 + lane;
-    const float* cosT = (const float*)(P.ws + (typeA ? WS_COSA : WS_COSH)); const float* sinT = (const float*)(P.ws + (typeA ? WS_SINA : WS_SINH));
-    const int nf = typeA ? 4 : 8;
-    const int dl = typeA ? (lane & 31) : lane;
-    const bool rot = dl < 2 * nf, first = dl < nf;
-    const int fi = dl & (nf - 1);
+DI void kmean_item(const Ctx& c, int item) {
+    CParams& P = *c.p; const int lane = c.lane;
+    const int hd = item >> 7, tb = item & 127, tok0 = tb * 256;
+    bf16_t* base = (bf16_t*)(P.ws + WS_BIG) + (size_t)tok0 * NQKV + COL_KC + hd * 64 + lane;
+    const float* cosT = (const float*)(P.ws + WS_COSH); const float* sinT = (const float*)(P.ws + WS_SINH);
+    const bool rot = lane < 16, first = lane < 8; const int fi = lane & 7;
     float sum = 0.f;
-#pragma unroll 4
+#pragma unroll 8
     for (int t = 0; t < 256; ++t) {
         const float own = bfu2f(base[(size_t)t * NQKV]);
-        const float par = __shfl_xor(own, nf);
+        const float par = __shfl_xor(own, 8);
         float v = own;
-        if (rot) { const float cs = cosT[(size_t)(tok0 + t) * nf + fi], sn = sinT[(size_t)(tok0 + t) * nf + fi];
+        if (rot) { const float cs = cosT[(size_t)(tok0 + t) * 8 + fi], sn = sinT[(size_t)(tok0 + t) * 8 + fi];
             v = first ? (own * cs - par * sn) : (own * cs + par * sn);
             base[(size_t)t * NQKV] = f2bf(v); }
         sum += v;
     }
-    if (kc_head >= 0) { const int b = tb >> 3, n = tb & 7; ((float*)(P.ws + WS_MISC + 4096))[((size_t)(b * 6 + kc_head) * 8 + n) * 64 + lane] = sum * (1.0f / 256.0f); }
+    const int b = tb >> 3, n = tb & 7; ((float*)(P.ws + WS_MISC + 4096))[((size_t)(b * 6 + hd) * 8 + n) * 64 + lane] = sum * (1.0f / 256.0f);
+}
+
+DI void rot_fast(const Ctx& c) {
+    CParams& P = *c.p;
+    bf16_t* QKV = (bf16_t*)(P.ws + WS_BIG);
+    const float* cosH = (const float*)(P.ws + WS_COSH); const float* sinH = (const float*)(P.ws + WS_SINH); const float* cosA = (const float*)(P.ws + WS_COSA); const float* sinA = (const float*)(P.ws + WS_SINA);
+    const int gt = c.bid * 512 + c.tid, ngt = c.G * 512;
+    for (int i = gt; i < MTOK * 34; i += ngt) {
+        const int tok = i / 34, sl = i % 34;
+        if (sl < 18) {
+            const int col = sl < 6 ? COL_QB + sl * 64 : (sl < 12 ? COL_KB + (sl - 6) * 64 : COL_QC + (sl - 12) * 64);
+            bf16_t* p = QKV + (size_t)tok * NQKV + col;
+            const bf16x8 a = *(const bf16x8*)p, b = *(const bf16x8*)(p + 8);
+            const f32x4* cp = (const f32x4*)(cosH + (size_t)tok * 8); const f32x4* sp = (const f32x4*)(sinH + (size_t)tok * 8);
+            const f32x4 c0 = cp[0], c1 = cp[1], s0 = sp[0], s1 = sp[1];
+            float o1[8], o2[8];
+#pragma unroll
+            for (int j = 0; j < 8; ++j) { const float x1 = bf2f(a[j]), x2 = bf2f(b[j]); const float cs = j < 4 ? c0[j & 3] : c1[j & 3], sn = j < 4 ? s0[j & 3] : s1[j & 3];
+                o1[j] = x1 * cs - x2 * sn; o2[j] = x2 * cs + x1 * sn; }
+            u32x4 w1, w2; w1.x = pk2(o1[0], o1[1]); w1.y = pk2(o1[2], o1[3]); w1.z = pk2(o1[4], o1[5]); w1.w = pk2(o1[6], o1[7]);
+            w2.x = pk2(o2[0], o2[1]); w2.y = pk2(o2[2], o2[3]); w2.z = pk2(o2[4], o2[5]); w2.w = pk2(o2[6], o2[7]);
+            *(u32x4*)p = w1; *(u32x4*)(p + 8) = w2;
+        } else {
+            bf16_t* p = QKV + (size_t)tok * NQKV + (sl - 18) * 32;
+            const bf16x8 a = *(const bf16x8*)p;
+            const f32x4 c0 = *(const f32x4*)(cosA + (size_t)tok * 4), s0 = *(const f32x4*)(sinA + (size_t)tok * 4);
+            float o[8];
+#pragma unroll
+            for (int j = 0; j < 4; ++j) { const float x1 = bf2f(a[j]), x2 = bf2f(a[4 + j]); o[j] = x1 * c0[j] - x2 * s0[j]; o[4 + j] = x2 * c0[j] + x1 * s0[j]; }
+            u32x4 w; w.x = pk2(o[0], o[1]); w.y = pk2(o[2], o[3]); w.z = pk2(o[4], o[5]); w.w = pk2(o[6], o[7]);
+            *(u32x4*)p = w;
+        }
+    }
 }
 
 DI void phase_post(const Ctx& c) {
-    const Params& P = *c.p;
-    constexpr int N_ROT = 32 * 128, N_VT = 28 * 16 * 32;
-    LAS bf16_t* tile = (LAS bf16_t*)(c.lds + c.wave * 8448);
+    CParams& P = *c.p;
+    constexpr int N_KM = 6 * 128, N_VT = 28 * 16 * 32;
+    LAS bf16_t* tile = (LAS bf16_t*)(c.lds + c.wave * 9216);
     const bf16_t* QKV = (const bf16_t*)(P.ws + WS_BIG);
-    for (int it = c.gw; it < N_ROT + N_VT; it += c.ngw) {
-        if (it < N_ROT) { rot_item(c, it); continue; }
-        const int v = it - N_ROT; const int slot = v / 512, rem = v % 512, b = rem >> 5, t0 = (rem & 31) * 64;
-        int col, d = 1;
-        if (slot < 4) col = COL_VA + slot * 64; else if (slot < 10) col = COL_VC + (slot - 4) * 64; else { const int hb = (slot - 10) / 3, br = (slot - 10) % 3; col = COL_VB + hb * 64; d = 1 << (2 * br); }
-        vt_item(QKV + ((size_t)b * SEQ + t0) * NQKV + col, NQKV, (bf16_t*)(P.ws + WS_VT) + (size_t)(slot * 16 + b) * 64 * SEQ, SEQ, t0, d, SEQ / d, tile, c.lane);
-    }
+    for (int it = c.gw; it < N_KM + N_VT; it += c.ngw) {
+        if (it < N_KM) { kmean_item(c, it); continue; }
+        const int v = it - N_KM; const int slot = v / 512, rem = v % 512, b = rem >> 5, t0 = (rem & 31) * 64;
+        int col, dsh = 0;
+        if (slot < 4) col = COL_VA + slot * 64; else if (slot < 10) col = COL_VC + (slot - 4) * 64; else { const int hb = (slot - 10) / 3, br = (slot - 10) % 3; col = COL_VB + hb * 64; dsh = 2 * br; }
+        vt_item(QKV + ((size_t)b * SEQ + t0) * NQKV + col, NQKV, (bf16_t*)(P.ws + WS_VT) + (size_t)(slot * 16 + b) * 64 * SEQ, SEQ, t0, dsh, SEQ >> dsh, tile, c.lane);
+    }
+    rot_fast(c);
 }
 
 DI void phase_att(const Ctx& c) {
-    const Params& P = *c.p; const int l = c.l;
+    CParams& P = *c.p; const int l = c.l;
     unsigned* cnt = (unsigned*)(P.ws + WS_MISC) + l;
     const float lam = ((const float*)(P.ws + WS_MISC + 256))[l];
     const float lam_init = lam_init_of(l);
@@ -565,7 +635,7 @@
 }
 
 DI void phase_merge(const Ctx& c) {
-    const Params& P = *c.p; const int l = c.l;
+    CParams& P = *c.p; const int l = c.l;
     const bf16_t* part = (const bf16_t*)(P.ws + WS_H); const float* lse = (const float*)(P.ws + WS_LSE); bf16_t* mixed = (bf16_t*)(P.ws + WS_MIXED);
     const int gt = c.bid * 512 + c.tid, ngt = c.G * 512;
     for (int i = gt; i < MTOK * 48; i += ngt) {
@@ -591,46 +661,47 @@
     pg8::gemm_phase<Epi, pg8::StaticOrder>(c.lds, g, S, E, c.tid);
 }
 
-__global__ void __launch_bounds__(512, 2) mega(Params P) {
+__global__ void __launch_bounds__(512, 2) mega(Params Parg) {
     extern __shared__ __attribute__((aligned(16))) unsigned char lds_raw[];
     cg::grid_group grid = cg::this_grid();
-    for (int ph = P.lo; ph < P.hi; ++ph) {
-        if (ph != P.lo) grid.sync();
+    const int ph_lo = Parg.lo, ph_hi = Parg.hi;
+    for (int ph = ph_lo; ph < ph_hi; ++ph) {
+        if (ph != ph_lo) grid.sync();
         int tid_l = threadIdx.x; asm volatile("" : "+v"(tid_l));
-        unsigned long long wsu = (unsigned long long)P.ws; asm volatile("" : "+s"(wsu));
-        unsigned char* ws = (unsigned char*)wsu;
-        Ctx c; c.p = &P; c.tid = tid_l; c.lane = c.tid & 63; c.wave = __builtin_amdgcn_readfirstlane(c.tid >> 6);
-        c.G = gridDim.x; c.bid = blockIdx.x; c.gw = c.bid * 8 + c.wave; c.ngw = c.G * 8; c.lds = (LAS unsigned char*)lds_raw;
-        bf16_t* Wb = (bf16_t*)(ws + WS_W); bf16_t* H = (bf16_t*)(ws + WS_H); bf16_t* ACT = (bf16_t*)(ws + WS_BIG); bf16_t* MIXED = (bf16_t*)(ws + WS_MIXED);
+        unsigned long long kpu = (unsigned long long)__builtin_amdgcn_kernarg_segment_ptr(); asm volatile("" : "+s"(kpu));
+        Ctx c; c.p = (CParams*)kpu; c.tid = tid_l; c.lane = c.tid & 63; c.wave = __builtin_amdgcn_readfirstlane(c.tid >> 6);
+        int G_l = gridDim.x, bid_l = blockIdx.x; asm volatile("" : "+s"(G_l), "+s"(bid_l));
+        c.G = G_l; c.bid = bid_l; c.gw = c.bid * 8 + c.wave; c.ngw = c.G * 8; c.lds = (LAS unsigned char*)lds_raw;
+#define PHASE_BEGIN unsigned long long kpl_ = kpu; asm volatile("" : "+s"(kpl_)); c.p = (CParams*)kpl_; CParams& P = *c.p; unsigned char* ws = P.ws; \
+        bf16_t* Wb = (bf16_t*)(ws + WS_W); bf16_t* XB = (bf16_t*)(ws + WS_H); bf16_t* ACT = (bf16_t*)(ws + WS_BIG); bf16_t* MIXED = (bf16_t*)(ws + WS_MIXED); (void)Wb; (void)XB; (void)ACT; (void)MIXED;
         if (ph == PH_FINAL) {
+            PHASE_BEGIN
             for (int m = c.gw; m < MTOK; m += c.ngw) norm_row_f32(P.out + (size_t)m * D, P.in[24], P.out + (size_t)m * D, c.lane);
             continue;
         }
         const int l = ph / PH_PER_LAYER, q = ph % PH_PER_LAYER; c.l = l;
         switch (q) {
-        case PH_CONV: phase_conv(c); break;
-        case PH_GU1: { pg8::EpiSwiglu E{ACT}; run_gemm(c, H, Wb + W_GU1, MTOK, 2 * FF, D, E); } break;
-        case PH_DN1: { pg8::EpiResid E{(l == 0) ? P.in[0] : P.out, P.out, 0.5f}; run_gemm(c, ACT, Wb + W_DN1, MTOK, D, FF, E); } break;
-        case PH_NMIX: norm_phase(c, P.out, P.in[7] + (size_t)l * D, H, MTOK); break;
-        case PH_WIN: { pg8::EpiStore E{ACT, NQKV}; run_gemm(c, H, Wb + W_IN, MTOK, NQKV, D, E); } break;
-        case PH_POST: phase_post(c); break;
-        case PH_ATT: phase_att(c); break;
-        case PH_MERGE: phase_merge(c); break;
-        case PH_WOUT: { pg8::EpiResid E{P.out, P.out, 1.0f}; run_gemm(c, MIXED, Wb + W_OUT, MTOK, D, D, E);
-                        pg8::EpiStore E2{(bf16_t*)(ws + WS_BIG + BIG_KVM), 512}; run_gemm(c, (const bf16_t*)(ws + WS_BIG + BIG_MEMN), Wb + W_MKV, MROWS, 512, D, E2); } break;
-        case PH_NMQ: {
-            norm_phase(c, P.out, P.in[15] + (size_t)l * D, H, MTOK);
-            LAS bf16_t* tile = (LAS bf16_t*)(c.lds + c.wave * 8448);
+        case PH_CONV: { PHASE_BEGIN phase_conv(c); } break;
+        case PH_GU1: { PHASE_BEGIN pg8::EpiSwiglu E{ACT, ssq_buf(ws, l, 0)}; run_gemm(c, XB, Wb + W_GU1, MTOK, 2 * FF, D, E); } break;
+        case PH_DN1: { PHASE_BEGIN pg8::EpiResid E{(l == 0) ? P.in[0] : P.out, P.out, 0.5f, XB, ssq_buf(ws, l, 1)}; run_gemm(c, ACT, Wb + W_DN1, MTOK, D, FF, E); } break;
+        case PH_WIN: { PHASE_BEGIN pg8::EpiStore E{ACT, NQKV, ssq_buf(ws, l, 1)}; run_gemm(c, XB, Wb + W_IN, MTOK, NQKV, D, E); } break;
+        case PH_POST: { PHASE_BEGIN phase_post(c); } break;
+        case PH_ATT: { PHASE_BEGIN phase_att(c); } break;
+        case PH_MERGE: { PHASE_BEGIN phase_merge(c); } break;
+        case PH_WOUT: { PHASE_BEGIN pg8::EpiResid E{P.out, P.out, 1.0f, XB, ssq_buf(ws, l, 2)}; run_gemm(c, MIXED, Wb + W_OUT, MTOK, D, D, E);
+                        pg8::EpiStore E2{(bf16_t*)(ws + WS_BIG + BIG_KVM), 512, nullptr}; run_gemm(c, (const bf16_t*)(ws + WS_BIG + BIG_MEMN), Wb + W_MKV, MROWS, 512, D, E2); } break;
+        case PH_MQ: { PHASE_BEGIN
+            LAS bf16_t* tile = (LAS bf16_t*)(c.lds + c.wave * 9216);
             for (int it = c.gw; it < 256; it += c.ngw) { const int b = it >> 4, hd = (it >> 2) & 3, t0 = (it & 3) * 64;
                 vt_item((const bf16_t*)(ws + WS_BIG + BIG_KVM) + ((size_t)b * MEMLEN + t0) * 512 + 256 + hd * 64, 512,
-                        (bf16_t*)(ws + WS_BIG + BIG_VTM) + (size_t)(b * 4 + hd) * 64 * MEMLEN, MEMLEN, t0, 1, MEMLEN, tile, c.lane); }
+                        (bf16_t*)(ws + WS_BIG + BIG_VTM) + (size_t)(b * 4 + hd) * 64 * MEMLEN, MEMLEN, t0, 0, MEMLEN, tile, c.lane); }
+            __syncthreads();
+            pg8::EpiStore E{(bf16_t*)(ws + WS_BIG + BIG_QM), 256, ssq_buf(ws, l, 2)}; run_gemm(c, XB, Wb + W_MQ, MTOK, 256, D, E);
         } break;
-        case PH_MQ: { pg8::EpiStore E{(bf16_t*)(ws + WS_BIG + BIG_QM), 256}; run_gemm(c, H, Wb + W_MQ, MTOK, 256, D, E); } break;
-        case PH_MATT: for (int it = c.gw; it < 16 * 4 * 64; it += c.ngw) attn_M_item(c, it >> 8, (it >> 6) & 3, it & 63); break;
-        case PH_MO: { pg8::EpiResid E{P.out, P.out, 1.0f}; run_gemm(c, (const bf16_t*)(ws + WS_BIG + BIG_OM), Wb + W_MO, MTOK, D, 256, E); } break;
-        case PH_NF2: norm_phase(c, P.out, P.in[20] + (size_t)l * D, H, MTOK); break;
-        case PH_GU2: { pg8::EpiSwiglu E{ACT}; run_gemm(c, H, Wb + W_GU2, MTOK, 2 * FF, D, E); } break;
-        case PH_DN2: { pg8::EpiResid E{P.out, P.out, 0.5f}; run_gemm(c, ACT, Wb + W_DN2, MTOK, D, FF, E); } break;
+        case PH_MATT: { PHASE_BEGIN } for (int it = c.gw; it < 16 * 4 * 64; it += c.ngw) attn_M_item(c, it >> 8, (it >> 6) & 3, it & 63); break;
+        case PH_MO: { PHASE_BEGIN pg8::EpiResid E{P.out, P.out, 1.0f, XB, ssq_buf(ws, l, 3)}; run_gemm(c, (const bf16_t*)(ws + WS_BIG + BIG_OM), Wb + W_MO, MTOK, D, 256, E); } break;
+        case PH_GU2: { PHASE_BEGIN pg8::EpiSwiglu E{ACT, ssq_buf(ws, l, 3)}; run_gemm(c, XB, Wb + W_GU2, MTOK, 2 * FF, D, E); } break;
+        case PH_DN2: { PHASE_BEGIN pg8::EpiResid E{P.out, P.out, 0.5f, (l == 0) ? XB : nullptr, (l == 0) ? ssq_buf(ws, 1, 0) : nullptr}; run_gemm(c, ACT, Wb + W_DN2, MTOK, D, FF, E); } break;
         default: break;
         }
     }
```

Result: faster. 6.328 ms (-8.7%).
